# Optimization experiments

Hardware: AMD Instinct MI355X
Metric: run time of the kernel (lower is better)

The kernel has to match this reference:

```python
"""One inference step of a 2-layer hybrid chunk-causal streaming encoder trunk, run for two request groups with shared weights.

Layer pattern (l = 0..DEPTH-1), residual stream shared by all sub-layers, pre-RMSNorm before each sub-layer:
  even l: one combined input projection -> [q | k | v | u]; mixer A = sliding-window (2 previous chunks + own chunk) grouped-query attention
          with QK-norm, learned per-head sinks and the shared T5 relative-position bias, computed in banded 64-query blocks;
          mixer B = multi-scale trailing mean pooling (windows 2/4/8/16 on four channel groups of u) minus the token, per-group
          linear map, per-channel scale; outputs concatenated -> one output projection.
  odd l:  short gated convolution y = W_out(B * conv3(C * h)), [B|C|h] = W_in x, depthwise causal width-3 conv.
  every l: squared-ReLU MLP (hidden 4*D_MODEL).

Inputs: x_prompt (BATCH, SEQ, D_MODEL), x_sample (DEC_BATCH, DEC_SEQ, D_MODEL),
  cache_k, cache_v (N_EVEN, DEC_BATCH, WIN, KV_HEADS, HEAD_DIM) with WIN = min(WINDOW, PAST_LEN) newest post-QK-norm K/V rows,
  state_pool (N_EVEN, DEC_BATCH, POOL_HIST, POOL_WIDTH) last 15 pooling-input rows,
  state_conv (N_ODD, DEC_BATCH, CONV_HIST, D_MODEL) last 2 convolution-input rows, then the weights.
Output tuple:
  (y_prompt (BATCH, SEQ, D_MODEL), y_sample (DEC_BATCH, DEC_SEQ, D_MODEL),
   new_k_prompt, new_v_prompt (N_EVEN, BATCH, WIN, KV_HEADS, HEAD_DIM), new_pool_prompt (N_EVEN, BATCH, POOL_HIST, POOL_WIDTH),
   new_conv_prompt (N_ODD, BATCH, CONV_HIST, D_MODEL),
   new_k_sample, new_v_sample (N_EVEN, DEC_BATCH, WIN, KV_HEADS, HEAD_DIM), new_pool_sample (N_EVEN, DEC_BATCH, POOL_HIST, POOL_WIDTH),
   new_conv_sample (N_ODD, DEC_BATCH, CONV_HIST, D_MODEL))
"""
import math
import jax, jax.numpy as jnp
from jax import lax

D_MODEL = 1024
BATCH = 2
SEQ = 16384
DEPTH = 2
DEC_BATCH = 8
DEC_SEQ = 16
PAST_LEN = 1024

CHUNK = 64
N_EVEN = (DEPTH + 1) // 2
N_ODD = DEPTH // 2
N_HEADS = 8
KV_HEADS = 2
HEAD_DIM = 64
GROUP = N_HEADS // KV_HEADS
WINDOW = 128
BAND_PREV = WINDOW // CHUNK
ATTN_WIDTH = N_HEADS * HEAD_DIM
KV_WIDTH = KV_HEADS * HEAD_DIM
NUM_BUCKETS = 32
MAX_DISTANCE = 128
POOL_WINDOWS = (2, 4, 8, 16)
POOL_GROUPS = 4
POOL_WIDTH = D_MODEL // 2
POOL_GW = POOL_WIDTH // POOL_GROUPS
POOL_HIST = max(POOL_WINDOWS) - 1
EVEN_IN = ATTN_WIDTH + 2 * KV_WIDTH + POOL_WIDTH
MIX_WIDTH = ATTN_WIDTH + POOL_WIDTH
CONV_WIDTH = 3
CONV_HIST = CONV_WIDTH - 1
D_FF = 4 * D_MODEL
EPS = 1e-6
NEG_INF = -1e30


def rms_norm(x, g):
    xf = x.astype(jnp.float32)
    y = xf * lax.rsqrt(jnp.mean(xf * xf, axis=-1, keepdims=True) + EPS)
    return (y * g.astype(jnp.float32)).astype(x.dtype)


def rel_bucket(rel):
    half = NUM_BUCKETS // 2
    max_exact = half // 2
    n = jnp.abs(rel)
    large = max_exact + (jnp.log(jnp.maximum(n, 1).astype(jnp.float32) / max_exact)
                         / math.log(MAX_DISTANCE / max_exact) * (half - max_exact)).astype(jnp.int32)
    large = jnp.minimum(large, half - 1)
    return jnp.where(rel > 0, half, 0) + jnp.where(n < max_exact, n, large)


def head_bias(rel_bias, rel):
    b = rel_bias[rel_bucket(rel)].astype(jnp.float32)
    q_len, k_len = rel.shape
    return jnp.transpose(b, (2, 0, 1)).reshape(KV_HEADS, GROUP, q_len, k_len)


def sink_softmax(logits, sinks):
    s = sinks.reshape(KV_HEADS, GROUP)[:, :, None, None].astype(jnp.float32)
    m = jnp.maximum(jnp.max(logits, axis=-1, keepdims=True), s)
    e = jnp.exp(logits - m)
    return e / (jnp.sum(e, axis=-1, keepdims=True) + jnp.exp(s - m))


def banded_attention_prompt(q, k, v, sinks, rel_bias):
    B, S = q.shape[:2]
    nc = S // CHUNK
    band = (BAND_PREV + 1) * CHUNK
    qb = q.reshape(B, nc, CHUNK, KV_HEADS, GROUP, HEAD_DIM)
    pad = ((0, 0), (BAND_PREV * CHUNK, 0), (0, 0), (0, 0))
    kc = jnp.pad(k, pad).reshape(B, nc + BAND_PREV, CHUNK, KV_HEADS, HEAD_DIM)
    vc = jnp.pad(v, pad).reshape(B, nc + BAND_PREV, CHUNK, KV_HEADS, HEAD_DIM)
    kb = jnp.concatenate([kc[:, j:j + nc] for j in range(BAND_PREV + 1)], axis=2)
    vb = jnp.concatenate([vc[:, j:j + nc] for j in range(BAND_PREV + 1)], axis=2)
    logits = jnp.einsum('bnqhgd,bnkhd->bnhgqk', qb, kb).astype(jnp.float32) * (HEAD_DIM ** -0.5)
    rel = jnp.arange(band)[None, :] - BAND_PREV * CHUNK - jnp.arange(CHUNK)[:, None]
    bias = head_bias(rel_bias, rel)
    valid = (jnp.arange(nc)[:, None] - BAND_PREV + jnp.arange(band)[None, :] // CHUNK) >= 0
    logits = jnp.where(valid[None, :, None, None, None, :], logits + bias, NEG_INF)
    p = sink_softmax(logits, sinks)
    out = jnp.einsum('bnhgqk,bnkhd->bnqhgd', p.astype(v.dtype), vb)
    return out.reshape(B, S, ATTN_WIDTH)


def window_attention_sample(q, k, v, cache_k, cache_v, sinks, rel_bias):
    B, L = q.shape[:2]
    wc = cache_k.shape[1]
    k_all = jnp.concatenate([cache_k, k], axis=1)
    v_all = jnp.concatenate([cache_v, v], axis=1)
    qh = q.reshape(B, L, KV_HEADS, GROUP, HEAD_DIM)
    logits = jnp.einsum('bqhgd,bkhd->bhgqk', qh, k_all).astype(jnp.float32) * (HEAD_DIM ** -0.5)
    qpos = PAST_LEN + jnp.arange(L)
    kpos = PAST_LEN - wc + jnp.arange(wc + L)
    p = sink_softmax(logits + head_bias(rel_bias, kpos[None, :] - qpos[:, None]), sinks)
    out = jnp.einsum('bhgqk,bkhd->bqhgd', p.astype(v.dtype), v_all)
    return out.reshape(B, L, ATTN_WIDTH), k_all[:, -wc:], v_all[:, -wc:]


def multiscale_pool(u_prev, u, pos0, w_map, scale):
    B, L = u.shape[:2]
    ext = jnp.concatenate([u_prev, u], axis=1)
    cs = jnp.cumsum(ext.astype(jnp.float32), axis=1)
    cs = jnp.pad(cs, ((0, 0), (1, 0), (0, 0)))
    pos = (pos0 + jnp.arange(L)).astype(jnp.float32)[None, :, None]
    uf = u.astype(jnp.float32)
    diffs = []
    for g, w in enumerate(POOL_WINDOWS):
        sl = slice(g * POOL_GW, (g + 1) * POOL_GW)
        s = cs[:, POOL_HIST + 1:, sl] - cs[:, POOL_HIST + 1 - w:POOL_HIST + 1 - w + L, sl]
        cnt = jnp.minimum(pos + 1.0, float(w))
        diffs.append(s / cnt - uf[..., sl])
    d = jnp.stack(diffs, axis=2).astype(u.dtype)
    y = jnp.einsum('blgc,gcd->blgd', d, w_map).reshape(B, L, POOL_WIDTH) * scale
    return y, ext[:, -POOL_HIST:]


def short_conv_mixer(xn, conv_prev, w_in, w_conv, w_out):
    L = xn.shape[1]
    b, c, h = jnp.split(xn @ w_in, 3, axis=-1)
    ext = jnp.concatenate([conv_prev, c * h], axis=1)
    y = sum(w_conv[j] * ext[:, j:j + L] for j in range(CONV_WIDTH))
    return (b * y) @ w_out, ext[:, -CONV_HIST:]


def sq_relu_mlp(xn, w1, w2):
    return jnp.square(jax.nn.relu(xn @ w1)) @ w2


def trunk(x, cache_k, cache_v, st_pool, st_conv, win, pos0, weights):
    (norm_mix, norm_ffn, ffn_w1, ffn_w2, ev_w_in, ev_w_out, q_norm, k_norm, attn_sinks,
     rel_bias, pool_w, pool_scale, conv_w_in, conv_w, conv_w_out) = weights
    prompt = cache_k is None
    B, L = x.shape[:2]
    nk, nv, npool, nconv = [], [], [], []
    for l in range(DEPTH):
        i = l // 2
        xn = rms_norm(x, norm_mix[l])
        if l % 2 == 0:
            q, k, v, u = jnp.split(xn @ ev_w_in[i], [ATTN_WIDTH, ATTN_WIDTH + KV_WIDTH, ATTN_WIDTH + 2 * KV_WIDTH], axis=-1)
            q = rms_norm(q.reshape(B, L, N_HEADS, HEAD_DIM), q_norm[i])
            k = rms_norm(k.reshape(B, L, KV_HEADS, HEAD_DIM), k_norm[i])
            v = v.reshape(B, L, KV_HEADS, HEAD_DIM)
            if prompt:
                a = banded_attention_prompt(q, k, v, attn_sinks[i], rel_bias)
                k_new, v_new = k[:, -win:], v[:, -win:]
                u_prev = jnp.zeros((B, POOL_HIST, POOL_WIDTH), u.dtype)
            else:
                a, k_new, v_new = window_attention_sample(q, k, v, cache_k[i], cache_v[i], attn_sinks[i], rel_bias)
                u_prev = st_pool[i]
            p, pool_new = multiscale_pool(u_prev, u, pos0, pool_w[i], pool_scale[i])
            y = jnp.concatenate([a, p], axis=-1) @ ev_w_out[i]
            nk.append(k_new); nv.append(v_new); npool.append(pool_new)
        else:
            conv_prev = jnp.zeros((B, CONV_HIST, D_MODEL), x.dtype) if prompt else st_conv[i]
            y, conv_new = short_conv_mixer(xn, conv_prev, conv_w_in[i], conv_w[i], conv_w_out[i])
            nconv.append(conv_new)
        x = x + y
        x = x + sq_relu_mlp(rms_norm(x, norm_ffn[l]), ffn_w1[l], ffn_w2[l])
    return x, jnp.stack(nk), jnp.stack(nv), jnp.stack(npool), jnp.stack(nconv)


def setup_inputs(seed: int = 0) -> dict:
    key = jax.random.key(seed)
    ks = jax.random.split(key, 24)
    f32 = jnp.float32
    nrm = lambda k, shape, s: jax.random.normal(k, shape, f32) * s
    win = min(WINDOW, PAST_LEN)
    return {
        'x_prompt': nrm(ks[0], (BATCH, SEQ, D_MODEL), 1.0),
        'x_sample': nrm(ks[1], (DEC_BATCH, DEC_SEQ, D_MODEL), 1.0),
        'cache_k': nrm(ks[2], (N_EVEN, DEC_BATCH, win, KV_HEADS, HEAD_DIM), 1.0),
        'cache_v': nrm(ks[3], (N_EVEN, DEC_BATCH, win, KV_HEADS, HEAD_DIM), 1.0),
        'state_pool': nrm(ks[4], (N_EVEN, DEC_BATCH, POOL_HIST, POOL_WIDTH), 1.0),
        'state_conv': nrm(ks[5], (N_ODD, DEC_BATCH, CONV_HIST, D_MODEL), 1.0),
        'norm_mix': 1.0 + nrm(ks[6], (DEPTH, D_MODEL), 0.05),
        'norm_ffn': 1.0 + nrm(ks[7], (DEPTH, D_MODEL), 0.05),
        'ffn_w1': nrm(ks[8], (DEPTH, D_MODEL, D_FF), D_MODEL ** -0.5),
        'ffn_w2': nrm(ks[9], (DEPTH, D_FF, D_MODEL), D_FF ** -0.5),
        'ev_w_in': nrm(ks[10], (N_EVEN, D_MODEL, EVEN_IN), D_MODEL ** -0.5),
        'ev_w_out': nrm(ks[11], (N_EVEN, MIX_WIDTH, D_MODEL), MIX_WIDTH ** -0.5),
        'q_norm': 1.0 + nrm(ks[12], (N_EVEN, HEAD_DIM), 0.05),
        'k_norm': 1.0 + nrm(ks[13], (N_EVEN, HEAD_DIM), 0.05),
        'attn_sinks': nrm(ks[14], (N_EVEN, N_HEADS), 0.5),
        'rel_bias': nrm(ks[15], (NUM_BUCKETS, N_HEADS), 0.5),
        'pool_w': nrm(ks[16], (N_EVEN, POOL_GROUPS, POOL_GW, POOL_GW), POOL_GW ** -0.5),
        'pool_scale': 1.0 + nrm(ks[17], (N_EVEN, POOL_WIDTH), 0.1),
        'conv_w_in': nrm(ks[18], (N_ODD, D_MODEL, 3 * D_MODEL), D_MODEL ** -0.5),
        'conv_w': nrm(ks[19], (N_ODD, CONV_WIDTH, D_MODEL), 0.5),
        'conv_w_out': nrm(ks[20], (N_ODD, D_MODEL, D_MODEL), D_MODEL ** -0.5),
    }


def reference(x_prompt, x_sample, cache_k, cache_v, state_pool, state_conv, norm_mix, norm_ffn, ffn_w1, ffn_w2,
              ev_w_in, ev_w_out, q_norm, k_norm, attn_sinks, rel_bias, pool_w, pool_scale, conv_w_in, conv_w, conv_w_out):
    weights = (norm_mix, norm_ffn, ffn_w1, ffn_w2, ev_w_in, ev_w_out, q_norm, k_norm, attn_sinks,
               rel_bias, pool_w, pool_scale, conv_w_in, conv_w, conv_w_out)
    win = cache_k.shape[2]
    y_prompt, k_p, v_p, pool_p, conv_p = trunk(x_prompt, None, None, None, None, win, 0, weights)
    y_sample, k_s, v_s, pool_s, conv_s = trunk(x_sample, cache_k, cache_v, state_pool, state_conv, win, PAST_LEN, weights)
    return (y_prompt, y_sample, k_p, v_p, pool_p, conv_p, k_s, v_s, pool_s, conv_s)
```

## Files before the change

kernel.hip:

```cpp
#include <hip/hip_runtime.h>
#include <cstdio>
#include <cstdint>

#define LAS __attribute__((address_space(3)))
#define GAS __attribute__((address_space(1)))
typedef unsigned short bf16;
typedef short bf16x8 __attribute__((ext_vector_type(8)));
typedef short s16x4 __attribute__((ext_vector_type(4)));
typedef float f32x2 __attribute__((ext_vector_type(2)));
typedef float f32x4 __attribute__((ext_vector_type(4)));
typedef float f32x16 __attribute__((ext_vector_type(16)));
typedef unsigned u32x2 __attribute__((ext_vector_type(2)));
typedef unsigned u32x4 __attribute__((ext_vector_type(4)));
typedef __bf16 bf16x2_t __attribute__((ext_vector_type(2)));

#ifndef MK_N_LAUNCHES
#define MK_N_LAUNCHES 1
#endif
constexpr int NPH = 11;
constexpr int N_LAUNCHES = MK_N_LAUNCHES;
static_assert(N_LAUNCHES == 1 || N_LAUNCHES == NPH, "MK_N_LAUNCHES is 1 or 11");

constexpr int DM = 1024, SEQ = 16384, NBATCH = 2, MPR = NBATCH * SEQ, MSR = 128, MT = MPR + MSR, NTILE = 128;
constexpr int EVIN = 1280, DFF = 4096, CIN = 3072;
constexpr float EPS = 1e-6f, LOG2E = 1.4426950408889634f, QSCALE = 0.125f * 1.4426950408889634f;
constexpr size_t O_YP = 0, O_YS = 33554432, O_KP = 33685504, O_VP = 33718272, O_PP = 33751040, O_CP = 33766400, O_KS = 33770496, O_VS = 33901568, O_PS = 34032640, O_CS = 34094080, O_END = 34110464;
constexpr size_t KiB = 1024, MiB = 1024 * 1024;
constexpr size_t WS_CTL = 0, CTL_ZERO_BYTES = 256 * KiB;
constexpr size_t WS_RINV0 = 256 * KiB;
constexpr size_t WS_SS = 512 * KiB;
constexpr size_t WS_POOLW = 2816 * KiB;
constexpr size_t WS_WIN = 3 * MiB;
constexpr size_t WS_WOUT = WS_WIN + 2560 * KiB;
constexpr size_t WS_W1 = WS_WOUT + 2 * MiB;
constexpr size_t WS_W2 = WS_W1 + 8 * MiB;
constexpr size_t WS_WCIN = WS_W2 + 8 * MiB;
constexpr size_t WS_WCOUT = WS_WCIN + 6 * MiB;
constexpr size_t WS_S0 = 32 * MiB;
constexpr size_t WS_S1 = WS_S0 + 65 * MiB;
constexpr size_t WS_QKVU = WS_S1 + 65 * MiB;
constexpr size_t WS_H = WS_QKVU + 81 * MiB;
constexpr size_t WS_W2B = WS_H + 257 * MiB;
constexpr size_t WS_END = WS_W2B + 8 * MiB;
static_assert(WS_WCOUT + 2 * MiB <= WS_S0 && (size_t)MT * 2048 <= 65 * MiB && (size_t)MT * 2560 <= 81 * MiB && (size_t)MT * 8192 <= 257 * MiB && WS_END <= 512 * MiB, "ws map");
static_assert(WS_SS + (size_t)MT * 64 + 128 * 32 * 4 <= WS_POOLW, "ws map ss (+ the sample rows' 32-slot table behind it)");
constexpr int CW_BAR = 4096;

__device__ __forceinline__ unsigned pk2(float lo, float hi) { f32x2 v = {lo, hi}; bf16x2_t b = __builtin_convertvector(v, bf16x2_t); return __builtin_bit_cast(unsigned, b); }
__device__ __forceinline__ u32x4 pk8(f32x4 a, f32x4 b) { u32x4 w; w.x = pk2(a[0], a[1]); w.y = pk2(a[2], a[3]); w.z = pk2(b[0], b[1]); w.w = pk2(b[2], b[3]); return w; }
__device__ __forceinline__ float bf_lo(unsigned w) { return __uint_as_float(w << 16); }
__device__ __forceinline__ float bf_hi(unsigned w) { return __uint_as_float(w & 0xffff0000u); }
__device__ __forceinline__ float sq4(f32x4 v) { return (v[0] * v[0] + v[1] * v[1]) + (v[2] * v[2] + v[3] * v[3]); }
__device__ __forceinline__ float wave_sum(float v) {
#pragma unroll
    for (int o = 1; o < 64; o <<= 1) v += __shfl_xor(v, o);
    return v;
}
__device__ __forceinline__ size_t be_off(size_t r, int c) { return (r >> 8) * (size_t)(256 * 2048) + (size_t)(c >> 5) * 8192 + (r & 255) * 32 + (c & 31); }
#define LDS_WAIT() asm volatile("s_waitcnt lgkmcnt(0)" ::: "memory")
#define VM_WAIT() asm volatile("s_waitcnt vmcnt(0)" ::: "memory")

namespace pg8 {
constexpr size_t WS_H_OFF = WS_H, WS_S0_OFF = WS_S0, WS_SS_OFF = WS_SS;
constexpr int RVT_UNITS_ = 12;
constexpr int BM = 256, BK = 64, HALF = 128, HTB = HALF * BK * 2, STAGE_BYTES = 8 * HTB, NXCD = 8, WGM = 8;
__host__ __device__ __forceinline__ int lds_byte(int r, int c) { const int st = (r >> 4) * 2 + (c >> 5), rr = r & 15, cc = c & 31, ob = rr * 64 + cc * 2; return st * 1024 + (ob ^ (((ob >> 9) & 1) << 5)); }
__host__ __device__ __forceinline__ void stage_rc(int b, int& R, int& C) { const int st = b / 1024, sb = b % 1024, swz = sb ^ (((sb >> 9) & 1) << 5); R = (st >> 1) * 16 + swz / 64; C = (st & 1) * 32 + (swz % 64) / 2; }
__host__ __device__ __forceinline__ int perm32(int rho) { const int n = rho >> 4, i = rho & 15; return 8 * (i >> 2) + 4 * n + (i & 3); }
struct Unit { int pm, pn, idx; };
struct StaticOrder {
    int nM, nN, nwg, G, c;
    __device__ void init(int nM_, int nN_, int G_, int c_) { nM = nM_; nN = nN_; nwg = nM * nN; G = G_; c = c_; }
    __device__ bool next(int i, Unit& u) const {
        const long L = (long)i * G + c; if (L >= nwg) return false;
        int wgid = (int)L; { const int q = nwg / NXCD, r = nwg % NXCD, xcd = wgid % NXCD, off = wgid / NXCD; wgid = (xcd < r ? xcd * (q + 1) : r * (q + 1) + (xcd - r) * q) + off; }
        const int nig = WGM * nN, gid = wgid / nig, fm = gid * WGM, gsz = (nM - fm) < WGM ? (nM - fm) : WGM;
        u.pm = fm + ((wgid % nig) % gsz); u.pn = (wgid % nig) / gsz; return true;
    }
};
template <int K> struct MapPlain {
    static constexpr int BMODE = 0; static constexpr bool ATILE = false;
    const char* A; const char* Bt;
    __device__ __forceinline__ void ptrs(const Unit& u, const char*& a, size_t& aH, const char*& b, size_t& bH) const {
        a = A + (size_t)u.pm * 256 * K * 2; aH = (size_t)128 * K * 2;
        b = Bt + (size_t)u.pn * 256 * K * 2; bH = (size_t)128 * K * 2; }
};
template <int K> struct MapHead {
    static constexpr int BMODE = 1; static constexpr bool ATILE = false;
    const char* A; const char* Bt;
    __device__ __forceinline__ void ptrs(const Unit& u, const char*& a, size_t& aH, const char*& b, size_t& bH) const {
        a = A + (size_t)u.pm * 256 * K * 2; aH = (size_t)128 * K * 2;
        b = Bt + (size_t)u.pn * 256 * K * 2; bH = (size_t)32 * K * 2; }
};
template <int K> struct MapHeadAT {
    static constexpr int BMODE = 1; static constexpr bool ATILE = true;
    const char* A; const char* Bt;
    __device__ __forceinline__ void ptrs(const Unit& u, const char*& a, size_t& aH, const char*& b, size_t& bH) const {
        a = A + (size_t)u.pm * 256 * K * 2; aH = (size_t)128 * 32 * 2;
        b = Bt + (size_t)u.pn * 256 * K * 2; bH = (size_t)32 * K * 2; }
};
template <int K> struct MapConvIn {
    static constexpr int BMODE = 0; static constexpr bool ATILE = false;
    const char* A; const char* Bt;
    __device__ __forceinline__ void ptrs(const Unit& u, const char*& a, size_t& aH, const char*& b, size_t& bH) const {
        a = A + (size_t)u.pm * 256 * K * 2; aH = (size_t)128 * K * 2;
        if (u.pn < 4) { b = Bt + (size_t)u.pn * 256 * K * 2; bH = (size_t)128 * K * 2; }
        else { b = Bt + (size_t)(1024 + 128 * (u.pn - 4)) * K * 2; bH = (size_t)1024 * K * 2; } }
};

template <int K> struct MapConvE {
    static constexpr int BMODE = 0; static constexpr bool ATILE = false;
    const char* A; const char* Bt;
    __device__ __forceinline__ void ptrs(const Unit& u, const char*& a, size_t& aH, const char*& b, size_t& bH) const {
        a = A + (size_t)u.pm * 256 * K * 2; aH = (size_t)128 * K * 2;
        b = Bt + (size_t)(1024 + 128 * u.pn) * K * 2; bH = (size_t)1024 * K * 2; }
};

template <int K, class Epi, class Map>
__device__ __forceinline__ void gemm_phase(LAS unsigned char* lds, const Map& MPp, const StaticOrder& S, const Epi& E) {
    int tid = threadIdx.x; asm volatile("" : "+v"(tid));
    const int wid = __builtin_amdgcn_readfirstlane(tid >> 6), lane = tid & 63, wr = wid >> 2, wc = wid & 3, fr = lane & 15, fq = lane >> 4;
    constexpr int nt = K / BK;
    unsigned voffA[2], voffB[2];
#pragma unroll
    for (int i = 0; i < 2; ++i) { int R, C; stage_rc(tid * 16 + i * 8192, R, C);
        const int Rb = (Map::BMODE == 1) ? (64 * (R >> 5) + perm32(R & 31)) : ((R & ~31) + perm32(R & 31));
        voffA[i] = Map::ATILE ? (unsigned)((C >> 5) * 8192 + R * 32 + (C & 31)) * 2u : (unsigned)(R * K + C) * 2u; voffB[i] = (unsigned)(Rb * K + C) * 2u; }
    const size_t kstep = (size_t)(BK * 2), kstepA = Map::ATILE ? (size_t)(256 * 64 * 2) : (size_t)(BK * 2);
    const unsigned ldsw = (unsigned)wid * 1024u;
    const int aoff = lds_byte(wr * 64 + fr, fq * 8), boff = lds_byte(wc * 32 + fr, fq * 8);
#define PG8_SA(b, h) (((b) * 2 + (h)) * HTB)
#define PG8_SB(b, h) ((4 + (b) * 2 + (h)) * HTB)
#define PG8_STAGE(bufoff, gbase, voff) do { _Pragma("unroll") for (int _i = 0; _i < 2; ++_i) \
        __builtin_amdgcn_global_load_lds((const unsigned*)((const char*)(gbase) + (voff)[_i]), (LAS unsigned*)(lds + (bufoff) + ldsw + _i * 8192), 16, 0, 0); } while (0)
#define PG8_LDA(dst, b, h) do { _Pragma("unroll") for (int m = 0; m < 4; ++m) _Pragma("unroll") for (int k = 0; k < 2; ++k) dst[m][k] = *(const LAS bf16x8*)(lds + PG8_SA(b, h) + aoff + m * 2048 + k * 1024); } while (0)
#define PG8_LDB(dst, b, h) do { _Pragma("unroll") for (int n = 0; n < 2; ++n) _Pragma("unroll") for (int k = 0; k < 2; ++k) dst[n][k] = *(const LAS bf16x8*)(lds + PG8_SB(b, h) + boff + n * 2048 + k * 1024); } while (0)
#define PG8_MMA(ai, bj, At, Bt) do { __builtin_amdgcn_s_setprio(1); _Pragma("unroll") for (int m = 0; m < 4; ++m) _Pragma("unroll") for (int n = 0; n < 2; ++n) _Pragma("unroll") for (int k = 0; k < 2; ++k) \
        acc[ai][bj][m][n] = __builtin_amdgcn_mfma_f32_16x16x32_bf16(Bt[n][k], At[m][k], acc[ai][bj][m][n], 0, 0, 0); __builtin_amdgcn_s_setprio(0); } while (0)
#define PG8_WAIT_V(n) asm volatile("s_waitcnt vmcnt(" #n ")" ::: "memory")
#define PG8_WAIT_L(n) asm volatile("s_waitcnt lgkmcnt(" #n ")" ::: "memory")
#define PG8_BAR __builtin_amdgcn_s_barrier()
#define PG8_SCHED __builtin_amdgcn_sched_barrier(0)
    Unit cur, nxt; int ui = 0; cur.idx = 0;
    if (!S.next(0, cur)) return;
    f32x4 acc[2][2][4][2];
#pragma unroll
    for (int a = 0; a < 2; ++a)
#pragma unroll
        for (int b = 0; b < 2; ++b)
#pragma unroll
            for (int m = 0; m < 4; ++m)
#pragma unroll
                for (int n = 0; n < 2; ++n) acc[a][b][m][n] = (f32x4){0.f, 0.f, 0.f, 0.f};
    bf16x8 At[4][2], B0[2][2], B1[2][2];
    const char* cA; const char* cB; size_t cAH, cBH;
    MPp.ptrs(cur, cA, cAH, cB, cBH);
    PG8_STAGE(PG8_SB(0, 0), cB, voffB); PG8_STAGE(PG8_SB(0, 1), cB + cBH, voffB); PG8_STAGE(PG8_SA(0, 0), cA, voffA); PG8_STAGE(PG8_SA(0, 1), cA + cAH, voffA);
    if (wr == 1) PG8_BAR;
    PG8_WAIT_V(2); PG8_BAR;
    PG8_STAGE(PG8_SB(1, 0), cB + kstep, voffB); PG8_STAGE(PG8_SA(1, 0), cA + kstepA, voffA); PG8_STAGE(PG8_SB(1, 1), cB + cBH + kstep, voffB);
    PG8_WAIT_V(6); PG8_BAR;
    for (;;) {
        const bool has_next = S.next(ui + 1, nxt); nxt.idx = ui + 1;
        const char* nA = cA; const char* nB = cB; size_t nAH = cAH, nBH = cBH;
        if (has_next) MPp.ptrs(nxt, nA, nAH, nB, nBH);
        for (int t = 0; t < nt; t += 2) {
            const bool last = (t == nt - 2);
            const char* a1 = cA + (size_t)(t + 1) * kstepA;
            const char* a2 = last ? nA : cA + (size_t)(t + 2) * kstepA; const char* b2 = last ? nB : cB + (size_t)(t + 2) * kstep;
            const size_t a2H = last ? nAH : cAH, b2H = last ? nBH : cBH;
            const char* a3 = a2 + kstepA; const char* b3 = b2 + kstep;
            PG8_LDB(B0, 0, 0); PG8_LDB(B1, 0, 1); PG8_SCHED; PG8_LDA(At, 0, 0); PG8_STAGE(PG8_SA(1, 1), a1 + cAH, voffA);
            PG8_WAIT_V(8); PG8_WAIT_L(0); PG8_BAR; PG8_MMA(0, 0, At, B0); PG8_MMA(0, 1, At, B1); PG8_BAR; PG8_SCHED;
            PG8_LDA(At, 0, 1); PG8_STAGE(PG8_SB(0, 0), b2, voffB); PG8_STAGE(PG8_SB(0, 1), b2 + b2H, voffB); PG8_STAGE(PG8_SA(0, 0), a2, voffA);
            PG8_WAIT_V(8); PG8_WAIT_L(0); PG8_BAR; PG8_MMA(1, 0, At, B0); PG8_MMA(1, 1, At, B1); PG8_BAR; PG8_SCHED;
            PG8_LDB(B0, 1, 0); PG8_LDB(B1, 1, 1); PG8_SCHED; PG8_LDA(At, 1, 0); PG8_STAGE(PG8_SA(0, 1), a2 + a2H, voffA);
            PG8_WAIT_V(8); PG8_WAIT_L(0); PG8_BAR; PG8_MMA(0, 0, At, B0); PG8_MMA(0, 1, At, B1); PG8_BAR; PG8_SCHED;
            PG8_LDA(At, 1, 1); PG8_STAGE(PG8_SB(1, 0), b3, voffB); PG8_STAGE(PG8_SB(1, 1), b3 + b2H, voffB); PG8_STAGE(PG8_SA(1, 0), a3, voffA);
            PG8_WAIT_V(8); PG8_WAIT_L(0); PG8_BAR; PG8_MMA(1, 0, At, B0); PG8_MMA(1, 1, At, B1); PG8_BAR; PG8_SCHED;
        }
        if (wr == 0) PG8_BAR;
        E(acc, cur, wr, wc, fr, fq);
        if (!has_next) break;
#pragma unroll
        for (int a = 0; a < 2; ++a)
#pragma unroll
            for (int b = 0; b < 2; ++b)
#pragma unroll
                for (int m = 0; m < 4; ++m)
#pragma unroll
                    for (int n = 0; n < 2; ++n) acc[a][b][m][n] = (f32x4){0.f, 0.f, 0.f, 0.f};
        cur = nxt; cA = nA; cB = nB; cAH = nAH; cBH = nBH; ++ui;
        if (wr == 1) PG8_BAR;
    }
    PG8_WAIT_V(0);
    PG8_BAR;
#undef PG8_SA
#undef PG8_SB
#undef PG8_STAGE
#undef PG8_LDA
#undef PG8_LDB
#undef PG8_MMA
#undef PG8_WAIT_V
#undef PG8_WAIT_L
#undef PG8_BAR
#undef PG8_SCHED
}

typedef const f32x4 (&AccRef)[2][2][4][2];
struct EpiInProj {
    bf16* QKVU; const float* rinv0; const float* qn; const float* kn; float* out;
    __device__ __forceinline__ void operator()(AccRef acc, const Unit& u, int wr, int wc, int fr, int fq) const {
        asm volatile("" : "+v"(fr), "+v"(fq));
        const int pn = u.pn;
        const int cb = 256 * pn + 64 * wc;
        const int kind = pn < 2 ? 0 : (pn == 2 ? (wc < 2 ? 1 : 2) : 3);
        const int g = wc & 1;
        f32x4 gv[2][2];
#pragma unroll
        for (int bj = 0; bj < 2; ++bj)
#pragma unroll
            for (int n = 0; n < 2; ++n) gv[bj][n] = (f32x4){1.f, 1.f, 1.f, 1.f};
        if (kind <= 1) { const float* gp = kind == 0 ? qn : kn; const float sc = kind == 0 ? QSCALE : 1.f;
#pragma unroll
            for (int bj = 0; bj < 2; ++bj)
#pragma unroll
                for (int n = 0; n < 2; ++n) gv[bj][n] = *(const f32x4*)(gp + 32 * bj + 8 * fq + 4 * n) * sc; }
        float rvs[2][4];
#pragma unroll
        for (int ai = 0; ai < 2; ++ai)
#pragma unroll
            for (int m = 0; m < 4; ++m) rvs[ai][m] = rinv0[256 * u.pm + 128 * ai + 64 * wr + 16 * m + fr];
#pragma unroll
        for (int ai = 0; ai < 2; ++ai) {
#pragma unroll
            for (int m = 0; m < 4; ++m) {
                const int rt = 128 * ai + 64 * wr + 16 * m + fr; const int r = 256 * u.pm + rt;
                const float rv = rvs[ai][m];
                f32x4 v[2][2];
#pragma unroll
                for (int bj = 0; bj < 2; ++bj)
#pragma unroll
                    for (int n = 0; n < 2; ++n) v[bj][n] = acc[ai][bj][m][n] * rv;
                if (kind <= 1) {
                    float ss = (sq4(v[0][0]) + sq4(v[0][1])) + (sq4(v[1][0]) + sq4(v[1][1]));
                    ss += __shfl_xor(ss, 16); ss += __shfl_xor(ss, 32);
                    const float rn = rsqrtf(ss * (1.0f / 64.0f) + EPS);
#pragma unroll
                    for (int bj = 0; bj < 2; ++bj)
#pragma unroll
                        for (int n = 0; n < 2; ++n) v[bj][n] = v[bj][n] * rn * gv[bj][n];
                }
                bf16* rowp = QKVU + (size_t)r * EVIN + cb + 8 * fq;
#pragma unroll
                for (int bj = 0; bj < 2; ++bj) *(u32x4*)(rowp + 32 * bj) = pk8(v[bj][0], v[bj][1]);
                if (kind == 1 || kind == 2) {
                    float* dst = nullptr;
                    if (ai == 1 && (u.pm & 63) == 63) { const int bb = u.pm >> 6, j = rt - 128; dst = out + (kind == 1 ? O_KP : O_VP) + ((size_t)(bb * 128 + j) * 2 + g) * 64; }
                    if (dst) {
#pragma unroll
                        for (int bj = 0; bj < 2; ++bj)
#pragma unroll
                            for (int n = 0; n < 2; ++n) *(f32x4*)(dst + 32 * bj + 8 * fq + 4 * n) = v[bj][n]; }
                } else if (kind == 3) {
                    const int ucol = 256 * (pn - 3) + 64 * wc + 8 * fq;
                    float* dst = nullptr;
                    if (ai == 1 && (u.pm & 63) == 63 && rt >= 241) { const int bb = u.pm >> 6; dst = out + O_PP + (size_t)(bb * 15 + rt - 241) * 512 + ucol; }
                    if (dst) {
#pragma unroll
                        for (int bj = 0; bj < 2; ++bj)
#pragma unroll
                            for (int n = 0; n < 2; ++n) *(f32x4*)(dst + 32 * bj + 4 * n) = v[bj][n]; }
                }
            }
        }
    }
};
__device__ __forceinline__ f32x4 bf4_lo(u32x4 w) { return (f32x4){bf_lo(w.x), bf_hi(w.x), bf_lo(w.y), bf_hi(w.y)}; }
__device__ __forceinline__ f32x4 bf4_hi(u32x4 w) { return (f32x4){bf_lo(w.z), bf_hi(w.z), bf_lo(w.w), bf_hi(w.w)}; }
template <int MODE> struct EpiResid {
    const float* xin_f; bf16* XR; float* SS; float* yout;
    __device__ __forceinline__ void operator()(AccRef acc, const Unit& u, int wr, int wc, int fr, int fq) const {
        asm volatile("" : "+v"(fr), "+v"(fq));
        const int c0 = 256 * u.pn + 64 * wc + 8 * fq;
        const size_t rbase = (size_t)256 * u.pm + 64 * wr + fr;
        if (MODE == 0) {
#pragma unroll
            for (int ai = 0; ai < 2; ++ai) {
                f32x4 xr[4][2][2];
#pragma unroll
                for (int m = 0; m < 4; ++m)
#pragma unroll
                    for (int bj = 0; bj < 2; ++bj) { const float* p = xin_f + (rbase + 128 * ai + 16 * m) * DM + c0 + 32 * bj; xr[m][bj][0] = *(const f32x4*)p; xr[m][bj][1] = *(const f32x4*)(p + 4); }
#pragma unroll
                for (int m = 0; m < 4; ++m) { const size_t r = rbase + 128 * ai + 16 * m; float ss = 0.f;
#pragma unroll
                    for (int bj = 0; bj < 2; ++bj) { const f32x4 v0 = acc[ai][bj][m][0] + xr[m][bj][0], v1 = acc[ai][bj][m][1] + xr[m][bj][1]; ss += sq4(v0) + sq4(v1);
                        *(u32x4*)(XR + r * DM + c0 + 32 * bj) = pk8(v0, v1); }
                    ss += __shfl_xor(ss, 16); ss += __shfl_xor(ss, 32); if (fq == 0) SS[r * 16 + 4 * u.pn + wc] = ss; }
            }
        } else {
            u32x4 xr[2][4][2];
#pragma unroll
            for (int ai = 0; ai < 2; ++ai)
#pragma unroll
                for (int m = 0; m < 4; ++m)
#pragma unroll
                    for (int bj = 0; bj < 2; ++bj) xr[ai][m][bj] = *(const u32x4*)(XR + (rbase + 128 * ai + 16 * m) * DM + c0 + 32 * bj);
#pragma unroll
            for (int ai = 0; ai < 2; ++ai)
#pragma unroll
                for (int m = 0; m < 4; ++m) { const size_t r = rbase + 128 * ai + 16 * m; float ss = 0.f;
#pragma unroll
                    for (int bj = 0; bj < 2; ++bj) { const f32x4 v0 = acc[ai][bj][m][0] + bf4_lo(xr[ai][m][bj]), v1 = acc[ai][bj][m][1] + bf4_hi(xr[ai][m][bj]);
                        if (MODE == 1) { ss += sq4(v0) + sq4(v1); *(u32x4*)(XR + r * DM + c0 + 32 * bj) = pk8(v0, v1); }
                        else { float* yp = yout + r * DM + c0 + 32 * bj; *(f32x4*)yp = v0; *(f32x4*)(yp + 4) = v1; } }
                    if (MODE == 1) { ss += __shfl_xor(ss, 16); ss += __shfl_xor(ss, 32); if (fq == 0) SS[r * 16 + 4 * u.pn + wc] = ss; } }
        }
    }
};
__device__ __forceinline__ float row_rinv(const float* SS, size_t r, int fq) {
    const f32x4 s4 = *(const f32x4*)(SS + r * 16 + 4 * fq); float s = (s4[0] + s4[1]) + (s4[2] + s4[3]);
    s += __shfl_xor(s, 16); s += __shfl_xor(s, 32);
    return rsqrtf(s * (1.0f / 1024.0f) + EPS);
}
__device__ __forceinline__ void rows_rinv(const float* SS, size_t rbase, int fq, float (&rv)[2][4]) {
    f32x4 s4[2][4];
#pragma unroll
    for (int ai = 0; ai < 2; ++ai)
#pragma unroll
        for (int m = 0; m < 4; ++m) s4[ai][m] = *(const f32x4*)(SS + (rbase + 128 * ai + 16 * m) * 16 + 4 * fq);
#pragma unroll
    for (int ai = 0; ai < 2; ++ai)
#pragma unroll
        for (int m = 0; m < 4; ++m) { float t = (s4[ai][m][0] + s4[ai][m][1]) + (s4[ai][m][2] + s4[ai][m][3]); t += __shfl_xor(t, 16); t += __shfl_xor(t, 32); rv[ai][m] = rsqrtf(t * (1.0f / 1024.0f) + EPS); }
}
struct EpiUp {
    bf16* H; const LAS float* rvt; const float* SS;
    __device__ __forceinline__ void operator()(AccRef acc, const Unit& u, int wr, int wc, int fr, int fq) const {
        asm volatile("" : "+v"(fr), "+v"(fq));
        const int c0 = 256 * u.pn + 64 * wc + 8 * fq;
        float rvs[2][4];
        if (u.idx < RVT_UNITS_) {
#pragma unroll
            for (int ai = 0; ai < 2; ++ai)
#pragma unroll
                for (int m = 0; m < 4; ++m) rvs[ai][m] = rvt[u.idx * 256 + 128 * ai + 64 * wr + 16 * m + fr];
        } else rows_rinv(SS, (size_t)256 * u.pm + 64 * wr + fr, fq, rvs);
#pragma unroll
        for (int ai = 0; ai < 2; ++ai) {
#pragma unroll
            for (int m = 0; m < 4; ++m) {
                const size_t r = (size_t)256 * u.pm + 128 * ai + 64 * wr + 16 * m + fr;
                const float rv = rvs[ai][m];
#pragma unroll
                for (int bj = 0; bj < 2; ++bj) {
                    f32x4 v0 = acc[ai][bj][m][0] * rv, v1 = acc[ai][bj][m][1] * rv;
#pragma unroll
                    for (int i = 0; i < 4; ++i) { const float a = fmaxf(v0[i], 0.f), b = fmaxf(v1[i], 0.f); v0[i] = a * a; v1[i] = b * b; }
                    __builtin_nontemporal_store(pk8(v0, v1), (u32x4*)(H + (size_t)u.pm * 256 * DFF + (size_t)(8 * u.pn + 2 * wc + bj) * 8192 + (size_t)(128 * ai + 64 * wr + 16 * m + fr) * 32 + 8 * fq));
                }
            }
        }
    }
};
struct EpiConvE {
    bf16* BE; const LAS float* rvt; const float* SS; float* out;
    __device__ __forceinline__ void operator()(AccRef acc, const Unit& u, int wr, int wc, int fr, int fq) const {
        asm volatile("" : "+v"(fr), "+v"(fq));
        float rvs[2][4];
        if (u.idx < RVT_UNITS_) {
#pragma unroll
            for (int ai = 0; ai < 2; ++ai)
#pragma unroll
                for (int m = 0; m < 4; ++m) rvs[ai][m] = rvt[u.idx * 256 + 128 * ai + 64 * wr + 16 * m + fr];
        } else rows_rinv(SS, (size_t)256 * u.pm + 64 * wr + fr, fq, rvs);
        const int ch0 = 128 * u.pn + 32 * wc + 8 * fq;
#pragma unroll
        for (int ai = 0; ai < 2; ++ai) {
#pragma unroll
            for (int m = 0; m < 4; ++m) {
                const int rt = 128 * ai + 64 * wr + 16 * m + fr; const size_t r = (size_t)256 * u.pm + rt;
                const float rv = rvs[ai][m];
                const f32x4 e0 = (acc[ai][0][m][0] * rv) * (acc[ai][1][m][0] * rv), e1 = (acc[ai][0][m][1] * rv) * (acc[ai][1][m][1] * rv);
                *(u32x4*)(BE + be_off(r, 1024 + ch0)) = pk8(e0, e1);
                float* dst = nullptr;
                if (ai == 1 && (u.pm & 63) == 63 && rt >= 254) { const int bb = u.pm >> 6; dst = out + O_CP + (size_t)(bb * 2 + rt - 254) * 1024 + ch0; }
                if (dst) { *(f32x4*)dst = e0; *(f32x4*)(dst + 4) = e1; }
            }
        }
    }
};
struct EpiConvB {
    unsigned char* ws; const float* cw; const LAS float* rvt;
    __device__ __forceinline__ void operator()(AccRef acc, const Unit& u, int wr, int wc, int fr, int fq) const {
        asm volatile("" : "+v"(fr), "+v"(fq));
        const bf16* BE = (const bf16*)(ws + WS_H_OFF); bf16* S0 = (bf16*)(ws + WS_S0_OFF);
        const LAS float* rvp = rvt + (u.idx < RVT_UNITS_ ? u.idx : 0) * 256 + 64 * wr + fr;
        const unsigned rb = 256u * (unsigned)u.pm + 64u * (unsigned)wr + (unsigned)fr;
#pragma unroll
        for (int bj = 0; bj < 2; ++bj) {
            const int ch0 = 256 * u.pn + 128 * bj + 32 * wc + 8 * fq;
            const u32x4 W0 = pk8(*(const f32x4*)(cw + ch0), *(const f32x4*)(cw + ch0 + 4)), W1 = pk8(*(const f32x4*)(cw + DM + ch0), *(const f32x4*)(cw + DM + ch0 + 4)),
                        W2 = pk8(*(const f32x4*)(cw + 2 * DM + ch0), *(const f32x4*)(cw + 2 * DM + ch0 + 4));
            u32x4 ec[3], en[3];
#define ECB_OFF(r_) ((((r_) >> 8) * (unsigned)(256 * 2048) + (unsigned)((1024 + ch0) >> 5) * 8192u + ((r_) & 255u) * 32u + (unsigned)(ch0 & 31)) * 2u)
#define ECB_LD(e_, k_) { const unsigned r_ = rb + 128u * ((k_) >> 2) + 16u * ((k_) & 3); const unsigned pos_ = r_ & (unsigned)(SEQ - 1); \
                e_[0] = *(const u32x4*)((const char*)BE + ECB_OFF(r_)); \
                { const unsigned r1_ = pos_ >= 1u ? r_ - 1u : r_; e_[1] = *(const u32x4*)((const char*)BE + ECB_OFF(r1_)); } \
                { const unsigned r2_ = pos_ >= 2u ? r_ - 2u : r_; e_[2] = *(const u32x4*)((const char*)BE + ECB_OFF(r2_)); } }
            ECB_LD(ec, 0)
#pragma unroll
            for (int k = 0; k < 8; ++k) {
                if (k + 1 < 8) ECB_LD(en, k + 1)
                const int ai = k >> 2, m = k & 3; const unsigned r = rb + 128u * ai + 16u * m; const unsigned pos = r & (unsigned)(SEQ - 1);
                const f32x4 z4 = {0.f, 0.f, 0.f, 0.f};
                const f32x4 e0a = bf4_lo(ec[0]), e0b = bf4_hi(ec[0]);
                const f32x4 e1a = pos >= 1u ? bf4_lo(ec[1]) : z4, e1b = pos >= 1u ? bf4_hi(ec[1]) : z4;
                const f32x4 e2a = pos >= 2u ? bf4_lo(ec[2]) : z4, e2b = pos >= 2u ? bf4_hi(ec[2]) : z4;
                const f32x4 ya = bf4_lo(W0) * e2a + bf4_lo(W1) * e1a + bf4_lo(W2) * e0a, yb = bf4_hi(W0) * e2b + bf4_hi(W1) * e1b + bf4_hi(W2) * e0b;
                const float rv = (u.idx < RVT_UNITS_) ? rvp[128 * ai + 16 * m] : row_rinv((const float*)(ws + WS_SS_OFF), (size_t)r, fq);
                *(u32x4*)((char*)S0 + (r * (unsigned)DM + (unsigned)ch0) * 2u) = pk8((acc[ai][bj][m][0] * rv) * ya, (acc[ai][bj][m][1] * rv) * yb);
#pragma unroll
                for (int q = 0; q < 3; ++q) ec[q] = en[q];
            }
#undef ECB_LD
#undef ECB_OFF
        }
    }
};
}


template <int K, int NF, int KS, class BRow, class Epi>
__device__ __forceinline__ void sample_gemm(LAS unsigned char* lds, const bf16* As, const int n_items, const int first, const int stride, const BRow& brow, const Epi& E, int lane, const int wave) {
    asm volatile("" : "+v"(lane));
    const int fr = lane & 15, fq = lane >> 4;
    constexpr int KQ = K / KS, UPI = (KS == 4) ? 4 : 8;
    for (int un = first; un < n_items * UPI; un += stride) {
        const int item = (KS == 4) ? (un >> 2) : (un >> 3), rg = (KS == 4) ? (un & 3) : ((un >> 1) & 3), mf = (KS == 4) ? (wave & 1) : (un & 1), kq = (KS == 4) ? (wave >> 1) : wave, mfs = (KS == 4) ? mf : 0;
        const int row = 32 * rg + 16 * mf + fr;
        const bf16* ap = As + (size_t)row * K + kq * KQ + 8 * fq;
        const bf16* bp[NF];
#pragma unroll
        for (int nf = 0; nf < NF; ++nf) bp[nf] = brow(item, nf) + (size_t)fr * K + kq * KQ + 8 * fq;
        f32x4 acc[NF];
#pragma unroll
        for (int nf = 0; nf < NF; ++nf) acc[nf] = (f32x4){0.f, 0.f, 0.f, 0.f};
        typename Epi::Pre pre = {};
        if (kq == 0) pre = E.pre(item, row, fr, fq);
#pragma unroll 8
        for (int ks = 0; ks < KQ / 32; ++ks) {
            const bf16x8 a = *(const bf16x8*)(ap + 32 * ks);
#pragma unroll
            for (int nf = 0; nf < NF; ++nf) { const bf16x8 b = *(const bf16x8*)(bp[nf] + 32 * ks); acc[nf] = __builtin_amdgcn_mfma_f32_16x16x32_bf16(b, a, acc[nf], 0, 0, 0); }
        }
        LAS f32x4* red = (LAS f32x4*)lds;
        if (kq > 0) {
#pragma unroll
            for (int nf = 0; nf < NF; ++nf) red[(((kq - 1) * 2 + mfs) * 64 + lane) * NF + nf] = acc[nf]; }
        __syncthreads();
        if (kq == 0) {
#pragma unroll
            for (int q = 0; q < KS - 1; ++q)
#pragma unroll
                for (int nf = 0; nf < NF; ++nf) acc[nf] += red[((q * 2 + mfs) * 64 + lane) * NF + nf];
            E(item, row, fr, fq, acc, pre);
        }
        __syncthreads();
    }
}
struct BRowPlain { const bf16* Bt; int K, NF; __device__ __forceinline__ const bf16* operator()(int item, int nf) const { return Bt + (size_t)(item * NF + nf) * 16 * K; } };
struct BRowConvIn { const bf16* Bt; __device__ __forceinline__ const bf16* operator()(int item, int nf) const { return Bt + (size_t)(1024 * nf + 16 * item) * DM; } };
struct SEpiInProj {
    bf16* QKVU; const float* rinv0; const float* qn; const float* kn; float* out;
    struct Pre { float rv; };
    __device__ __forceinline__ Pre pre(int item, int row, int fr, int fq) const { Pre p; p.rv = rinv0[(size_t)MPR + row]; return p; }
    __device__ __forceinline__ void operator()(int item, int row, int fr, int fq, f32x4 (&acc)[4], const Pre& pr) const {
        const int kind = item < 8 ? 0 : (item < 10 ? 1 : (item < 12 ? 2 : 3)), g = item & 1;
        const size_t r = (size_t)MPR + row; const float rv = pr.rv;
        f32x4 v[4];
#pragma unroll
        for (int nf = 0; nf < 4; ++nf) v[nf] = acc[nf] * rv;
        if (kind <= 1) {
            float ss = (sq4(v[0]) + sq4(v[1])) + (sq4(v[2]) + sq4(v[3]));
            ss += __shfl_xor(ss, 16); ss += __shfl_xor(ss, 32);
            const float rn = rsqrtf(ss * (1.0f / 64.0f) + EPS) * (kind == 0 ? QSCALE : 1.f); const float* gp = (kind == 0 ? qn : kn) + 4 * fq;
#pragma unroll
            for (int nf = 0; nf < 4; ++nf) v[nf] = v[nf] * rn * *(const f32x4*)(gp + 16 * nf);
        }
        bf16* rowp = QKVU + r * EVIN + 64 * item + 4 * fq;
#pragma unroll
        for (int nf = 0; nf < 4; ++nf) { u32x2 w; w.x = pk2(v[nf][0], v[nf][1]); w.y = pk2(v[nf][2], v[nf][3]); *(u32x2*)(rowp + 16 * nf) = w; }
        const int b = row >> 4, i16 = row & 15;
        float* dst = nullptr;
        if (kind == 1 || kind == 2) dst = out + (kind == 1 ? O_KS : O_VS) + ((size_t)(b * 128 + 112 + i16) * 2 + g) * 64 + 4 * fq;
        else if (kind == 3 && i16 >= 1) dst = out + O_PS + (size_t)(b * 15 + i16 - 1) * 512 + 64 * (item - 12) + 4 * fq;
        if (dst) {
#pragma unroll
            for (int nf = 0; nf < 4; ++nf) *(f32x4*)(dst + 16 * nf) = v[nf]; }
    }
};
template <int MODE, int NF> struct SEpiResid {
    const float* xin_f; bf16* XR; float* SSS; float* yout;
    struct Pre { u32x2 w[NF]; };
    __device__ __forceinline__ Pre pre(int item, int row, int fr, int fq) const { Pre p;
#pragma unroll
        for (int nf = 0; nf < NF; ++nf) p.w[nf] = *(const u32x2*)(XR + ((size_t)MPR + row) * DM + 16 * NF * item + 4 * fq + 16 * nf);
        return p; }
    __device__ __forceinline__ void operator()(int item, int row, int fr, int fq, f32x4 (&acc)[NF], const Pre& pr) const {
        const size_t r = (size_t)MPR + row; const int c = 16 * NF * item + 4 * fq;
        float ss = 0.f;
#pragma unroll
        for (int nf = 0; nf < NF; ++nf) {
            f32x4 x;
            if (MODE == 0) x = *(const f32x4*)(xin_f + (size_t)row * DM + c + 16 * nf);
            else { const u32x2 w = pr.w[nf]; x[0] = bf_lo(w.x); x[1] = bf_hi(w.x); x[2] = bf_lo(w.y); x[3] = bf_hi(w.y); }
            const f32x4 v = acc[nf] + x;
            if (MODE == 2) *(f32x4*)(yout + (size_t)row * DM + c + 16 * nf) = v;
            else { ss += sq4(v); u32x2 w; w.x = pk2(v[0], v[1]); w.y = pk2(v[2], v[3]); *(u32x2*)(XR + r * DM + c + 16 * nf) = w; }
        }
        if (MODE != 2) { static_assert(MODE == 2 || NF == 2, "32-slot layout"); ss += __shfl_xor(ss, 16); ss += __shfl_xor(ss, 32); if (fq == 0) SSS[row * 32 + item] = ss; }
    }
};
struct SRowPre { f32x4 a, b; };
__device__ __forceinline__ SRowPre srow_pre(const float* SSS, int row, int fq) { SRowPre p; p.a = *(const f32x4*)(SSS + row * 32 + 8 * fq); p.b = *(const f32x4*)(SSS + row * 32 + 8 * fq + 4); return p; }
__device__ __forceinline__ float srow_rinv(const SRowPre& p) {
    float s = ((p.a[0] + p.a[1]) + (p.a[2] + p.a[3])) + ((p.b[0] + p.b[1]) + (p.b[2] + p.b[3]));
    s += __shfl_xor(s, 16); s += __shfl_xor(s, 32);
    return rsqrtf(s * (1.0f / 1024.0f) + EPS);
}
struct SEpiUp {
    bf16* H; const float* SS;
    typedef SRowPre Pre;
    __device__ __forceinline__ Pre pre(int item, int row, int fr, int fq) const { return srow_pre(SS, row, fq); }
    __device__ __forceinline__ void operator()(int item, int row, int fr, int fq, f32x4 (&acc)[4], const Pre& pr) const {
        const size_t r = (size_t)MPR + row; const float rv = srow_rinv(pr);
#pragma unroll
        for (int nf = 0; nf < 4; ++nf) { f32x4 v = acc[nf] * rv;
#pragma unroll
            for (int i = 0; i < 4; ++i) { const float a = fmaxf(v[i], 0.f); v[i] = a * a; }
            u32x2 w; w.x = pk2(v[0], v[1]); w.y = pk2(v[2], v[3]); *(u32x2*)(H + r * DFF + 64 * item + 16 * nf + 4 * fq) = w; }
    }
};
struct SEpiConvIn {
    bf16* BE; const float* SS; float* out;
    typedef SRowPre Pre;
    __device__ __forceinline__ Pre pre(int item, int row, int fr, int fq) const { return srow_pre(SS, row, fq); }
    __device__ __forceinline__ void operator()(int item, int row, int fr, int fq, f32x4 (&acc)[3], const Pre& pr) const {
        const size_t r = (size_t)MPR + row; const float rv = srow_rinv(pr);
        const int ch0 = 16 * item + 4 * fq;
        { const f32x4 v = acc[0] * rv; u32x2 w; w.x = pk2(v[0], v[1]); w.y = pk2(v[2], v[3]); *(u32x2*)(BE + r * 2048 + ch0) = w; }
        const f32x4 e = (acc[1] * rv) * (acc[2] * rv);
        u32x2 w; w.x = pk2(e[0], e[1]); w.y = pk2(e[2], e[3]); *(u32x2*)(BE + r * 2048 + 1024 + ch0) = w;
        const int b = row >> 4, i16 = row & 15;
        if (i16 >= 14) *(f32x4*)(out + O_CS + (size_t)(b * 2 + i16 - 14) * 1024 + ch0) = e;
    }
};

#define XB_TMO      128
#define XB_XCNT(j)  (256  + 64 * (j))
#define XB_XSUB(j)  (1280 + 64 * (j))
#define XB_XGEN(j)  (2304 + 64 * (j))
#define XB_TOP      3328
#define XB_TOPGEN   3392
#define XCD_BAR_WORDS 3456
#define XB_SPIN_CAP (1u << 18)
__device__ __forceinline__ unsigned xb_ld(unsigned* p)              { return __hip_atomic_load(p, __ATOMIC_RELAXED, __HIP_MEMORY_SCOPE_AGENT); }
__device__ __forceinline__ unsigned xb_add(unsigned* p, unsigned v) { return __hip_atomic_fetch_add(p, v, __ATOMIC_RELAXED, __HIP_MEMORY_SCOPE_AGENT); }
__device__ __forceinline__ unsigned xb_xcc_id() { return (unsigned)__builtin_amdgcn_s_getreg((3 << 11) | 20) & 0xFu; }
#define XB_SPIN(cond, bar) do { unsigned _sp = 0; while (cond) { __builtin_amdgcn_s_sleep(1); \
    if ((++_sp & 255u) == 0u) { if (xb_ld(&(bar)[XB_TMO])) break; if (_sp > XB_SPIN_CAP) { atomicAdd(&(bar)[XB_TMO], 1u); break; } } } } while (0)
struct XcdBarrier { unsigned* bar; unsigned x; volatile LAS unsigned* st; };
__device__ __forceinline__ XcdBarrier xcd_barrier_post(unsigned* bar, volatile LAS unsigned* st) {
    XcdBarrier b; b.bar = bar; b.x = xb_xcc_id(); b.st = st;
    if (threadIdx.x == 0) (void)xb_add(&bar[XB_XCNT(b.x)], 1u);
    return b;
}
__device__ __forceinline__ void xcd_barrier_complete(unsigned* bar, unsigned x, unsigned& nloc, unsigned& nx) {
    const unsigned G = gridDim.x * gridDim.y * gridDim.z;
    unsigned sum, cnt, mine, sp = 0u;
    for (;;) {
        sum = 0u; cnt = 0u; mine = 0u;
#pragma unroll
        for (unsigned j = 0; j < 16; ++j) { const unsigned c = xb_ld(&bar[XB_XCNT(j)]); sum += c; cnt += (c > 0u) ? 1u : 0u; mine = (j == x) ? c : mine; }
        if (sum == G) break;
        __builtin_amdgcn_s_sleep(1);
        if ((++sp & 255u) == 0u) { if (xb_ld(&bar[XB_TMO])) break; if (sp > XB_SPIN_CAP) { atomicAdd(&bar[XB_TMO], 1u); break; } }
    }
    nloc = mine > 0u ? mine : 1u; nx = cnt > 0u ? cnt : 1u;
}
__device__ __forceinline__ void xcd_barrier(const XcdBarrier& b) {
    asm volatile("s_waitcnt vmcnt(0)" ::: "memory");
    __syncthreads();
    if (threadIdx.x == 0) {
        unsigned* bar = b.bar; asm volatile("" : "+s"(bar));
        __builtin_amdgcn_s_waitcnt(0);
        unsigned nloc = b.st[0], nx = b.st[1];
        if (nloc == 0u) { xcd_barrier_complete(bar, b.x, nloc, nx); b.st[0] = nloc; b.st[1] = nx; }
        const unsigned old = xb_add(&bar[XB_XSUB(b.x)], 1u);
        const unsigned gen = old / nloc;
        if (old + 1u == (gen + 1u) * nloc) {
            __builtin_amdgcn_fence(__ATOMIC_RELEASE, "agent");
            asm volatile("s_waitcnt vmcnt(0)" ::: "memory");
            const unsigned og = xb_add(&bar[XB_TOP], 1u);
            const unsigned tg = og / nx;
            __builtin_amdgcn_fence(__ATOMIC_ACQUIRE, "agent");
            if (og + 1u == (tg + 1u) * nx) xb_add(&bar[XB_TOPGEN], 1u);
            else XB_SPIN(xb_ld(&bar[XB_TOPGEN]) == tg, bar);
            xb_add(&bar[XB_XGEN(b.x)], 1u);
            asm volatile("s_waitcnt vmcnt(0)" ::: "memory");
        } else {
            __builtin_amdgcn_fence(__ATOMIC_ACQUIRE, "agent");
            XB_SPIN(xb_ld(&bar[XB_XGEN(b.x)]) == gen, bar);
            asm volatile("s_waitcnt vmcnt(0)" ::: "memory");
        }
    }
    __syncthreads();
}

constexpr int RING_OFF = 0, RING_BYTES = 131072;
constexpr int LDSCTL_OFF = RING_BYTES, MISC_OFF = LDSCTL_OFF + 320;
constexpr int RVT_OFF = LDSCTL_OFF + 512, RVT_UNITS = pg8::RVT_UNITS_;
constexpr int LDS_BYTES = 147456;
constexpr int AT_KL = 0, AT_VL = 24576, AT_BIAS = 49152, AT_WSF = 57344, AT_OST = 59392;
constexpr int PL_D = 0, PL_W = 32768;

__device__ __forceinline__ void build_row_scales(LAS unsigned char* lds, const pg8::StaticOrder& S, const float* SS) {
    int tid = threadIdx.x; asm volatile("" : "+v"(tid));
    LAS float* tab = (LAS float*)(lds + RVT_OFF);
    const int half = tid >> 8, t = tid & 255;
    for (int i0 = 0; i0 < RVT_UNITS; i0 += 4) {
        f32x4 p[2][4]; bool ok[2];
#pragma unroll
        for (int j = 0; j < 2; ++j) { pg8::Unit u; ok[j] = S.next(i0 + 2 * j + half, u); const size_t r = ok[j] ? (size_t)256 * u.pm + t : 0;
#pragma unroll
            for (int q = 0; q < 4; ++q) p[j][q] = *(const f32x4*)(SS + r * 16 + 4 * q); }
#pragma unroll
        for (int j = 0; j < 2; ++j) if (ok[j]) { const f32x4 a = (p[j][0] + p[j][1]) + (p[j][2] + p[j][3]); tab[(i0 + 2 * j + half) * 256 + t] = rsqrtf(((a[0] + a[1]) + (a[2] + a[3])) * (1.0f / 1024.0f) + EPS); }
        pg8::Unit u2; if (!S.next(i0 + 4, u2)) break;
    }
    __syncthreads();
}

template <bool GAIN>
__device__ __forceinline__ void transpose_item(const float* W, int K, int N, bf16* WT, const float* gain, LAS float* scr, int item, int lane) {
    const int nblk = N / 32, kb = item / nblk, nb = item % nblk, k0 = 64 * kb, n0 = 32 * nb;
    float wv[32];
    const float* wp = W + (size_t)(k0 + (lane >> 5)) * N + n0 + (lane & 31);
#pragma unroll
    for (int i = 0; i < 32; ++i) wv[i] = wp[(size_t)(2 * i) * N];
    float gl = 1.f; if (GAIN) gl = gain[k0 + lane];
#pragma unroll
    for (int i = 0; i < 32; ++i) { const int kk = 2 * i + (lane >> 5); const float gk = GAIN ? __shfl(gl, kk) : 1.f; scr[kk * 33 + (lane & 31)] = wv[i] * gk; }
    LDS_WAIT(); asm volatile("" ::: "memory");
    const int c = lane & 7;
#pragma unroll
    for (int j = 0; j < 4; ++j) { const int n = (lane >> 3) + 8 * j; const LAS float* s = scr + (8 * c) * 33 + n;
        u32x4 o; o.x = pk2(s[0 * 33], s[1 * 33]); o.y = pk2(s[2 * 33], s[3 * 33]); o.z = pk2(s[4 * 33], s[5 * 33]); o.w = pk2(s[6 * 33], s[7 * 33]);
        *(u32x4*)(WT + (size_t)(n0 + n) * K + k0 + 8 * c) = o; }
    LDS_WAIT(); asm volatile("" ::: "memory");
}

__device__ __forceinline__ int crow(int r, int hi) { return (r & 3) + 8 * (r >> 2) + 4 * hi; }
__device__ __forceinline__ void pv64(f32x16* o, int vb, bf16x8 pa0, bf16x8 pa1, bf16x8 pa2, bf16x8 pa3) {
#pragma unroll
    for (int d0 = 0; d0 < 2; ++d0) { s16x4 lo[4], hi[4];
#pragma unroll
        for (int ks = 0; ks < 4; ++ks) {
            asm volatile("ds_read_b64_tr_b16 %0,%1 offset:%c2" : "=&v"(lo[ks]) : "v"(vb), "i"(d0 * 4096 + ks * 1024) : "memory");
            asm volatile("ds_read_b64_tr_b16 %0,%1 offset:%c2" : "=&v"(hi[ks]) : "v"(vb), "i"(d0 * 4096 + ks * 1024 + 512) : "memory"); }
        asm volatile("s_waitcnt lgkmcnt(0)" ::: "memory"); __builtin_amdgcn_sched_barrier(0);
#define PK(k) (bf16x8){lo[k][0], lo[k][1], lo[k][2], lo[k][3], hi[k][0], hi[k][1], hi[k][2], hi[k][3]}
        o[d0] = __builtin_amdgcn_mfma_f32_32x32x16_bf16(pa0, PK(0), o[d0], 0, 0, 0);
        o[d0] = __builtin_amdgcn_mfma_f32_32x32x16_bf16(pa1, PK(1), o[d0], 0, 0, 0);
        o[d0] = __builtin_amdgcn_mfma_f32_32x32x16_bf16(pa2, PK(2), o[d0], 0, 0, 0);
        o[d0] = __builtin_amdgcn_mfma_f32_32x32x16_bf16(pa3, PK(3), o[d0], 0, 0, 0);
#undef PK
    }
}
__device__ __forceinline__ void attn_unit(LAS unsigned char* lds, const bf16* QKVU, bf16* MIX, const float* cache_k, const float* cache_v, const float* sinks,
                                          const int samp, const int b, const int c, const int g, const int wid) {
    int tid = threadIdx.x; asm volatile("" : "+v"(tid)); const int lane = tid & 63;
    LAS unsigned char* kl = lds + AT_KL; LAS unsigned char* vl = lds + AT_VL;
    u32x4 kvr[3], vvr[3];
    if (!samp) {
#pragma unroll
        for (int i = 0; i < 3; ++i) {
            const int p = tid + 512 * i, key = p >> 3, ch = p & 7;
            long t = 64 * (c - 2) + key; if (t < 0) t = 0;
            const bf16* rowp = QKVU + ((size_t)b * SEQ + (size_t)t) * EVIN;
            kvr[i] = *(const u32x4*)(rowp + 512 + 64 * g + 8 * ch); vvr[i] = *(const u32x4*)(rowp + 640 + 64 * g + 8 * ch);
        }
    } else {
        f32x4 ck[2][2], cv[2][2];
#pragma unroll
        for (int i = 0; i < 2; ++i) { const int p = tid + 512 * i, key = p >> 3, ch = p & 7; const size_t o = ((size_t)(b * 128 + key) * 2 + g) * 64 + 8 * ch;
            ck[i][0] = *(const f32x4*)(cache_k + o); ck[i][1] = *(const f32x4*)(cache_k + o + 4); cv[i][0] = *(const f32x4*)(cache_v + o); cv[i][1] = *(const f32x4*)(cache_v + o + 4); }
        { const int p = tid + 1024, key = p >> 3, ch = p & 7; const int kk = key < 144 ? key - 128 : 0;
          const bf16* rowp = QKVU + (size_t)(MPR + 16 * b + kk) * EVIN;
          kvr[2] = *(const u32x4*)(rowp + 512 + 64 * g + 8 * ch); vvr[2] = *(const u32x4*)(rowp + 640 + 64 * g + 8 * ch);
          if (key >= 144) { kvr[2] = (u32x4){0u, 0u, 0u, 0u}; vvr[2] = kvr[2]; } }
#pragma unroll
        for (int i = 0; i < 2; ++i) { kvr[i] = pk8(ck[i][0], ck[i][1]); vvr[i] = pk8(cv[i][0], cv[i][1]); }
    }
#pragma unroll
    for (int i = 0; i < 3; ++i) {
        const int p = tid + 512 * i, key = p >> 3, ch = p & 7;
        *(LAS u32x4*)(kl + (key >> 6) * 8192 + ch * 1024 + (key & 63) * 16) = kvr[i];
        *(LAS u32x4*)(vl + (key >> 6) * 8192 + (ch >> 2) * 4096 + ((key & 63) >> 4) * 1024 + (key & 15) * 64 + (ch & 3) * 16) = vvr[i];
    }
    const int hl = wid >> 1, qh = wid & 1, r32 = lane & 31, hi = lane >> 5, head = 4 * g + hl;
    const int q = samp ? (r32 & 15) : (32 * qh + r32);
    const size_t qrow = samp ? (size_t)(MPR + 16 * b + (r32 & 15)) : ((size_t)b * SEQ + 64 * c + q);
    const bf16* qp = QKVU + qrow * EVIN + 64 * head + 8 * hi;
    bf16x8 qr[4];
#pragma unroll
    for (int d0 = 0; d0 < 4; ++d0) qr[d0] = *(const bf16x8*)(qp + 16 * d0);
    __syncthreads();
    const LAS float* bt = (const LAS float*)(lds + AT_BIAS) + head * 256 + 63 - q;
    f32x16 p[6];
#pragma unroll
    for (int kt = 0; kt < 6; ++kt)
#pragma unroll
        for (int r = 0; r < 16; ++r) p[kt][r] = bt[32 * kt + crow(r, hi)];
#pragma unroll
    for (int kt = 0; kt < 6; ++kt) {
        const LAS unsigned char* kb = kl + (kt >> 1) * 8192 + hi * 1024 + ((kt & 1) * 32 + r32) * 16;
#pragma unroll
        for (int d0 = 0; d0 < 4; ++d0) { const bf16x8 kf = *(const LAS bf16x8*)(kb + d0 * 2048); p[kt] = __builtin_amdgcn_mfma_f32_32x32x16_bf16(kf, qr[d0], p[kt], 0, 0, 0); }
    }
    const int j0 = samp ? 0 : (c >= 2 ? 0 : 128 - 64 * c), j1 = samp ? 144 : 192;
    if (j0 > 0 || j1 < 192) {
#pragma unroll
        for (int kt = 0; kt < 6; ++kt)
#pragma unroll
            for (int r = 0; r < 16; ++r) { const int j = 32 * kt + crow(r, hi); if (j < j0 || j >= j1) p[kt][r] = -1e30f; }
    }
    const float sk = sinks[head] * LOG2E;
    float mx = sk;
#pragma unroll
    for (int kt = 0; kt < 6; ++kt)
#pragma unroll
        for (int r = 0; r < 16; ++r) mx = fmaxf(mx, p[kt][r]);
    mx = fmaxf(mx, __shfl_xor(mx, 32));
    float sum = 0.f;
#pragma unroll
    for (int kt = 0; kt < 6; ++kt)
#pragma unroll
        for (int r = 0; r < 16; ++r) { const float e = __builtin_amdgcn_exp2f(p[kt][r] - mx); p[kt][r] = e; sum += e; }
    sum += __shfl_xor(sum, 32);
    const float inv = 1.0f / (sum + __builtin_amdgcn_exp2f(sk - mx));
    f32x16 o[2]; o[0] = f32x16{}; o[1] = f32x16{};
    const int vb0 = (int)(unsigned)(uintptr_t)vl + ((lane >> 4) & 1) * 32 + (lane & 3) * 8 + (4 * hi + ((lane & 15) >> 2)) * 64;
#pragma unroll
    for (int t = 0; t < 3; ++t) {
        const f32x16& pa = p[2 * t]; const f32x16& pb = p[2 * t + 1];
        const u32x4 w0 = {pk2(pa[0], pa[1]), pk2(pa[2], pa[3]), pk2(pa[4], pa[5]), pk2(pa[6], pa[7])}, w1 = {pk2(pa[8], pa[9]), pk2(pa[10], pa[11]), pk2(pa[12], pa[13]), pk2(pa[14], pa[15])};
        const u32x4 w2 = {pk2(pb[0], pb[1]), pk2(pb[2], pb[3]), pk2(pb[4], pb[5]), pk2(pb[6], pb[7])}, w3 = {pk2(pb[8], pb[9]), pk2(pb[10], pb[11]), pk2(pb[12], pb[13]), pk2(pb[14], pb[15])};
        pv64(o, vb0 + t * 8192, __builtin_bit_cast(bf16x8, w0), __builtin_bit_cast(bf16x8, w1), __builtin_bit_cast(bf16x8, w2), __builtin_bit_cast(bf16x8, w3));
    }
    int lane2 = threadIdx.x & 63; asm volatile("" : "+v"(lane2));
    const int r32b = lane2 & 31, hib = lane2 >> 5;
    LAS float* wsf = (LAS float*)(lds + AT_WSF) + wid * 64;
    if (hib == 0) wsf[r32b] = inv;
    LDS_WAIT(); __builtin_amdgcn_wave_barrier();
    float rli[16];
#pragma unroll
    for (int r = 0; r < 16; ++r) rli[r] = wsf[crow(r, hib)];
    LAS bf16* stg = (LAS bf16*)(lds + AT_OST) + wid * 2048;
#pragma unroll
    for (int r = 0; r < 16; ++r) { const int orow = crow(r, hib);
#pragma unroll
        for (int d0 = 0; d0 < 2; ++d0) stg[orow * 64 + d0 * 32 + r32b] = (bf16)(pk2(o[d0][r] * rli[r], 0.f) & 0xffffu); }
    LDS_WAIT(); __builtin_amdgcn_wave_barrier();
#pragma unroll
    for (int i = 0; i < 4; ++i) { const int row = i * 8 + (lane2 >> 3), ch = lane2 & 7; const u32x4 v = *(const LAS u32x4*)(stg + row * 64 + ch * 8);
        if (!samp) *(u32x4*)(MIX + ((size_t)b * SEQ + 64 * c + 32 * qh + row) * DM + 64 * head + ch * 8) = v;
        else if (qh == 0 && row < 16) *(u32x4*)(MIX + (size_t)(MPR + 16 * b + row) * DM + 64 * head + ch * 8) = v; }
    __syncthreads();
}

template <int W> __device__ __forceinline__ void pool_group(LAS unsigned char* dt, const float (&x0)[31], const float (&x1)[31], const int pos0, const bool fixed_cnt, const int lane) {
    float s0 = 0.f, s1 = 0.f;
#pragma unroll
    for (int k = 1; k < W; ++k) { s0 += x0[15 - k]; s1 += x1[15 - k]; }
#pragma unroll
    for (int i = 0; i < 16; ++i) {
        s0 += x0[15 + i]; s1 += x1[15 + i];
        const int pos = pos0 + i; const float cnt = fixed_cnt ? (float)W : (float)((pos + 1) < W ? (pos + 1) : W);
        const float ic = 1.0f / cnt;
        const float d0 = s0 * ic - x0[15 + i], d1 = s1 * ic - x1[15 + i];
        *(LAS unsigned*)(dt + i * 256 + ((((lane >> 2) ^ i) & 15) << 4) + (lane & 3) * 4) = pk2(d0, d1);
        s0 -= x0[15 + i - (W - 1)]; s1 -= x1[15 + i - (W - 1)];
    }
}
template <bool WLDS>
__device__ __forceinline__ void pool_item(LAS unsigned char* lds, const bf16* QKVU, bf16* MIX, const float* state_pool, const bf16* POOLW, const float* pool_scale,
                                          const int samp, const size_t row0  , const int sb  , const int g, const int wid) {
    int lane = threadIdx.x & 63; asm volatile("" : "+v"(lane));
    LAS unsigned char* dt = lds + PL_D + wid * 4096;
    const int fr = lane & 15, fq = lane >> 4;
    const int t0 = samp ? 1024 : (int)(row0 & (SEQ - 1));
    {
        float x0[31], x1[31];
        const int col = 768 + 128 * g + 2 * lane;
        unsigned wseg[16];
#pragma unroll
        for (int e = 0; e < 16; ++e) wseg[e] = *(const unsigned*)(QKVU + (row0 + e) * EVIN + col);
        if (samp) {
            const float* sp = state_pool + (size_t)sb * 15 * 512 + 128 * g + 2 * lane;
            f32x2 hv[15];
#pragma unroll
            for (int e = 0; e < 15; ++e) hv[e] = *(const f32x2*)(sp + (size_t)e * 512);
#pragma unroll
            for (int e = 0; e < 15; ++e) { x0[e] = hv[e][0]; x1[e] = hv[e][1]; }
        } else if (t0 == 0) {
#pragma unroll
            for (int e = 0; e < 15; ++e) { x0[e] = 0.f; x1[e] = 0.f; }
        } else {
            unsigned wh[15];
#pragma unroll
            for (int e = 0; e < 15; ++e) wh[e] = *(const unsigned*)(QKVU + (row0 - 15 + e) * EVIN + col);
#pragma unroll
            for (int e = 0; e < 15; ++e) { x0[e] = bf_lo(wh[e]); x1[e] = bf_hi(wh[e]); }
        }
#pragma unroll
        for (int e = 0; e < 16; ++e) { x0[15 + e] = bf_lo(wseg[e]); x1[15 + e] = bf_hi(wseg[e]); }
        if (g == 0) pool_group<2>(dt, x0, x1, t0, samp != 0, lane);
        else if (g == 1) pool_group<4>(dt, x0, x1, t0, samp != 0, lane);
        else if (g == 2) pool_group<8>(dt, x0, x1, t0, samp != 0, lane);
        else pool_group<16>(dt, x0, x1, t0, samp != 0, lane);
    }
    LDS_WAIT(); __builtin_amdgcn_wave_barrier();
    bf16x8 wf[8][4];
    if (WLDS) {
        const LAS unsigned char* pw = lds + PL_W + (g & 1) * 32768 + fr * 256;
#pragma unroll
        for (int nf = 0; nf < 8; ++nf)
#pragma unroll
            for (int ks = 0; ks < 4; ++ks) wf[nf][ks] = *(const LAS bf16x8*)(pw + nf * 4096 + ((((4 * ks + fq) ^ fr) & 15) << 4));
    } else {
        const bf16* wp = POOLW + (size_t)g * 16384 + (size_t)fr * 128 + 8 * fq;
#pragma unroll
        for (int nf = 0; nf < 8; ++nf)
#pragma unroll
            for (int ks = 0; ks < 4; ++ks) wf[nf][ks] = *(const bf16x8*)(wp + (size_t)nf * 16 * 128 + 32 * ks);
    }
    bf16x8 af[4];
#pragma unroll
    for (int ks = 0; ks < 4; ++ks) af[ks] = *(const LAS bf16x8*)(dt + fr * 256 + ((((4 * ks + fq) ^ fr) & 15) << 4));
    const float* scp = pool_scale + 128 * g + 4 * fq;
    bf16* orow = MIX + (row0 + fr) * DM + 512 + 128 * g + 4 * fq;
#pragma unroll
    for (int nf = 0; nf < 8; ++nf) {
        f32x4 acc = {0.f, 0.f, 0.f, 0.f};
#pragma unroll
        for (int ks = 0; ks < 4; ++ks) acc = __builtin_amdgcn_mfma_f32_16x16x32_bf16(wf[nf][ks], af[ks], acc, 0, 0, 0);
        const f32x4 sc = *(const f32x4*)(scp + 16 * nf);
        acc = acc * sc;
        u32x2 w; w.x = pk2(acc[0], acc[1]); w.y = pk2(acc[2], acc[3]);
        *(u32x2*)(orow + 16 * nf) = w;
    }
    LDS_WAIT(); __builtin_amdgcn_wave_barrier();
}

template <int W> __device__ __forceinline__ void pool_seg_loads(const bf16* QKVU, const size_t row0, const int g, const int lane, unsigned (&raw)[W + 15]) {
    const bf16* p = QKVU + row0 * EVIN + 768 + 128 * g + 2 * lane;
#pragma unroll
    for (int e = 0; e < 16; ++e) raw[W - 1 + e] = *(const unsigned*)(p + (size_t)e * EVIN);
}
template <int W> __device__ __forceinline__ void pool_halo_loads(const bf16* QKVU, const size_t row0, const int g, const int lane, unsigned (&raw)[W + 15]) {
    const bf16* p = QKVU + row0 * EVIN + 768 + 128 * g + 2 * lane;
#pragma unroll
    for (int e = 0; e < W - 1; ++e) raw[e] = *(const unsigned*)(p - (size_t)(W - 1 - e) * EVIN);
}
template <int W> __device__ __forceinline__ void pool_halo_zero(unsigned (&raw)[W + 15]) {
#pragma unroll
    for (int e = 0; e < W - 1; ++e) raw[e] = 0u;
}
template <int W> __device__ __forceinline__ void pool_compute(LAS unsigned char* lds, bf16* MIX, const float* pool_scale, const unsigned (&raw)[W + 15], const size_t row0, const int t0, const int g, const int wid, const int lane) {
    LAS unsigned char* dt = lds + PL_D + wid * 4096;
    const int fr = lane & 15, fq = lane >> 4;
    float s0 = 0.f, s1 = 0.f;
#pragma unroll
    for (int e = 0; e < W - 1; ++e) { s0 += bf_lo(raw[e]); s1 += bf_hi(raw[e]); }
#pragma unroll
    for (int i = 0; i < 16; ++i) {
        const float u0 = bf_lo(raw[W - 1 + i]), u1 = bf_hi(raw[W - 1 + i]);
        s0 += u0; s1 += u1;
        const int pos = t0 + i; const float ic = 1.0f / (float)((pos + 1) < W ? (pos + 1) : W);
        *(LAS unsigned*)(dt + i * 256 + ((((lane >> 2) ^ i) & 15) << 4) + (lane & 3) * 4) = pk2(s0 * ic - u0, s1 * ic - u1);
        s0 -= bf_lo(raw[i]); s1 -= bf_hi(raw[i]);
    }
    LDS_WAIT(); __builtin_amdgcn_wave_barrier();
    bf16x8 wf[8][4];
    const LAS unsigned char* pw = lds + PL_W + (g & 1) * 32768 + fr * 256;
#pragma unroll
    for (int nf = 0; nf < 8; ++nf)
#pragma unroll
        for (int ks = 0; ks < 4; ++ks) wf[nf][ks] = *(const LAS bf16x8*)(pw + nf * 4096 + ((((4 * ks + fq) ^ fr) & 15) << 4));
    bf16x8 af[4];
#pragma unroll
    for (int ks = 0; ks < 4; ++ks) af[ks] = *(const LAS bf16x8*)(dt + fr * 256 + ((((4 * ks + fq) ^ fr) & 15) << 4));
    const float* scp = pool_scale + 128 * g + 4 * fq;
    bf16* orow = MIX + (row0 + fr) * DM + 512 + 128 * g + 4 * fq;
#pragma unroll
    for (int nf = 0; nf < 8; ++nf) {
        f32x4 acc = {0.f, 0.f, 0.f, 0.f};
#pragma unroll
        for (int ks = 0; ks < 4; ++ks) acc = __builtin_amdgcn_mfma_f32_16x16x32_bf16(wf[nf][ks], af[ks], acc, 0, 0, 0);
        const f32x4 sc = *(const f32x4*)(scp + 16 * nf);
        acc = acc * sc;
        u32x2 w; w.x = pk2(acc[0], acc[1]); w.y = pk2(acc[2], acc[3]);
        *(u32x2*)(orow + 16 * nf) = w;
    }
    LDS_WAIT(); __builtin_amdgcn_wave_barrier();
}
__device__ __forceinline__ void pool_stage_weights(LAS unsigned char* lds, const u32x4 (&wv)[8], const int t2) {
#pragma unroll
    for (int i = 0; i < 8; ++i) { const int chunk = t2 + 512 * i, row = chunk >> 4, c16 = chunk & 15; *(LAS u32x4*)(lds + PL_W + row * 256 + (((c16 ^ row) & 15) << 4)) = wv[i]; }
}
__device__ __forceinline__ void pool_unit_prompt(LAS unsigned char* lds, const bf16* QKVU, bf16* MIX, const bf16* POOLW, const float* pool_scale, const size_t row0, const int wid) {
    int t2 = threadIdx.x; asm volatile("" : "+v"(t2)); const int lane = t2 & 63;
    const int t0 = (int)(row0 & (SEQ - 1));
    u32x4 wv0[8], wv1[8];
#pragma unroll
    for (int i = 0; i < 8; ++i) wv0[i] = *(const u32x4*)(POOLW + (size_t)(t2 + 512 * i) * 8);
    unsigned r0[17], r1[19], r2[23], r3[31];
    pool_seg_loads<2>(QKVU, row0, 0, lane, r0); pool_seg_loads<4>(QKVU, row0, 1, lane, r1); pool_seg_loads<8>(QKVU, row0, 2, lane, r2); pool_seg_loads<16>(QKVU, row0, 3, lane, r3);
    if (t0 != 0) { pool_halo_loads<2>(QKVU, row0, 0, lane, r0); pool_halo_loads<4>(QKVU, row0, 1, lane, r1); pool_halo_loads<8>(QKVU, row0, 2, lane, r2); pool_halo_loads<16>(QKVU, row0, 3, lane, r3); }
    else { pool_halo_zero<2>(r0); pool_halo_zero<4>(r1); pool_halo_zero<8>(r2); pool_halo_zero<16>(r3); }
#pragma unroll
    for (int i = 0; i < 8; ++i) wv1[i] = *(const u32x4*)(POOLW + 32768 + (size_t)(t2 + 512 * i) * 8);
    pool_stage_weights(lds, wv0, t2);
    __syncthreads();
    pool_compute<2>(lds, MIX, pool_scale, r0, row0, t0, 0, wid, lane);
    pool_compute<4>(lds, MIX, pool_scale, r1, row0, t0, 1, wid, lane);
    __syncthreads();
    pool_stage_weights(lds, wv1, t2);
    __syncthreads();
    pool_compute<8>(lds, MIX, pool_scale, r2, row0, t0, 2, wid, lane);
    pool_compute<16>(lds, MIX, pool_scale, r3, row0, t0, 3, wid, lane);
    __syncthreads();
}

struct Args { const float* in[21]; float* out; unsigned char* ws; int ph_lo, ph_hi; };
static_assert(sizeof(Args) == 21 * 8 + 8 + 8 + 8, "Args has no padding");
static_assert(RVT_OFF + RVT_UNITS * 1024 <= LDS_BYTES, "row-scale table fits");

#define CAS __attribute__((address_space(4)))
__global__ void __launch_bounds__(512, 2) trunk_fwd(Args args_unused) {
    extern __shared__ __attribute__((aligned(16))) unsigned char lds_raw[];
    LAS unsigned char* lds = (LAS unsigned char*)lds_raw;
    volatile LAS unsigned* MISC = (volatile LAS unsigned*)(lds + MISC_OFF);
    const int wave = __builtin_amdgcn_readfirstlane(threadIdx.x >> 6);
    const int G = gridDim.x; const int bx = blockIdx.x; const int vcu = (G % 8 == 0) ? (bx % 8) * (G / 8) + bx / 8 : bx;
    const CAS Args* kp0 = (const CAS Args*)__builtin_amdgcn_kernarg_segment_ptr();
#define KP(name) const CAS Args* name = kp0; asm volatile("" : "+s"(name))
#define WSP(kp, off) ((kp)->ws + (off))
    for (int u = threadIdx.x; u < (LDS_BYTES - LDSCTL_OFF) / 4; u += 512) ((LAS unsigned*)(lds + LDSCTL_OFF))[u] = 0u;
    __syncthreads();
    XcdBarrier bar;
    { KP(kp); unsigned* ctl = (unsigned*)WSP(kp, WS_CTL); bar.bar = ctl + CW_BAR; bar.x = 0; bar.st = nullptr;
      if (N_LAUNCHES == 1) bar = xcd_barrier_post(ctl + CW_BAR, MISC + 8); }
#ifndef PROBE_DUP
#define PROBE_DUP (-1)
#endif
#define REP(k) for (int rep_ = 0; rep_ < ((PROBE_DUP == (k)) ? 2 : 1); ++rep_)
#define IN(k) (true)
#define PH_TID() int tid = threadIdx.x; asm volatile("" : "+v"(tid)); const int lane = tid & 63
#define SEAM(k) do { if (IN(k) && IN((k) + 1)) xcd_barrier(bar); } while (0)
    const int gw = vcu * 8 + wave, NGW = G * 8;

    REP(0) {
    if (IN(0)) {
        PH_TID(); KP(kp); unsigned char* ws = kp->ws; float* out = kp->out;
        const float* x_prompt = kp->in[0]; const float* x_sample = kp->in[1]; const float* cache_k = kp->in[2]; const float* cache_v = kp->in[3];
        const float* norm_mix = kp->in[6]; const float* norm_ffn = kp->in[7]; const float* ffn_w1 = kp->in[8]; const float* ffn_w2 = kp->in[9]; const float* ev_w_in = kp->in[10]; const float* ev_w_out = kp->in[11];
        const float* pool_w = kp->in[16]; const float* conv_w_in = kp->in[18]; const float* conv_w_out = kp->in[20];
        float* RINV0 = (float*)(ws + WS_RINV0); bf16* POOLW = (bf16*)(ws + WS_POOLW); bf16* WIN = (bf16*)(ws + WS_WIN); bf16* WOUT = (bf16*)(ws + WS_WOUT); bf16* W1 = (bf16*)(ws + WS_W1); bf16* W2 = (bf16*)(ws + WS_W2);
        bf16* WCIN = (bf16*)(ws + WS_WCIN); bf16* WCOUT = (bf16*)(ws + WS_WCOUT); bf16* S1 = (bf16*)(ws + WS_S1);
        LAS float* scr = (LAS float*)(lds + RING_OFF + wave * 16384);
        constexpr int I_IN = 16 * 40, I_OUT = 16 * 32, I_W1 = 16 * 128, I_W2 = 64 * 32, I_CIN = 16 * 96, I_COUT = 16 * 32, I_PW = 4 * 8;
        constexpr int NITEMS = I_IN + I_OUT + I_W1 + I_W2 + I_CIN + I_COUT + I_PW;
        for (int it = gw; it < NITEMS; it += NGW) {
            int r = it;
            if (r < I_IN) { transpose_item<true>(ev_w_in, DM, EVIN, WIN, norm_mix, scr, r, lane); continue; } r -= I_IN;
            if (r < I_OUT) { transpose_item<false>(ev_w_out, DM, DM, WOUT, nullptr, scr, r, lane); continue; } r -= I_OUT;
            if (r < I_W1) { transpose_item<true>(ffn_w1, DM, DFF, W1, norm_ffn, scr, r, lane); continue; } r -= I_W1;
            if (r < I_W2) { transpose_item<false>(ffn_w2, DFF, DM, W2, nullptr, scr, r, lane); continue; } r -= I_W2;
            if (r < I_CIN) { transpose_item<true>(conv_w_in, DM, CIN, WCIN, norm_mix + DM, scr, r, lane); continue; } r -= I_CIN;
            if (r < I_COUT) { transpose_item<false>(conv_w_out, DM, DM, WCOUT, nullptr, scr, r, lane); continue; } r -= I_COUT;
            { const int g = r >> 3; transpose_item<false>(pool_w + (size_t)g * 16384, 128, 128, POOLW + (size_t)g * 16384, nullptr, scr, r & 7, lane); }
        }
        for (int m = gw * 4; m < MT; m += NGW * 4) {
            const float* xr = (m < MPR) ? x_prompt + (size_t)m * DM : x_sample + (size_t)(m - MPR) * DM;
            const f32x4* x4 = (const f32x4*)xr + lane;
            f32x4 v[4][4]; float sr[4];
#pragma unroll
            for (int q = 0; q < 4; ++q)
#pragma unroll
                for (int j = 0; j < 4; ++j) v[q][j] = x4[256 * q + 64 * j];
#pragma unroll
            for (int q = 0; q < 4; ++q) { sr[q] = (sq4(v[q][0]) + sq4(v[q][1])) + (sq4(v[q][2]) + sq4(v[q][3])); }
#pragma unroll
            for (int o = 1; o < 64; o <<= 1) {
#pragma unroll
                for (int q = 0; q < 4; ++q) sr[q] += __shfl_xor(sr[q], o); }
            if (lane < 4) { const float sv = lane == 0 ? sr[0] : (lane == 1 ? sr[1] : (lane == 2 ? sr[2] : sr[3])); RINV0[m + lane] = rsqrtf(sv * (1.0f / 1024.0f) + EPS); }
#pragma unroll
            for (int q = 0; q < 4; ++q) { u32x2* o8 = (u32x2*)(S1 + (size_t)(m + q) * DM) + lane;
#pragma unroll
                for (int j = 0; j < 4; ++j) { u32x2 w; w.x = pk2(v[q][j][0], v[q][j][1]); w.y = pk2(v[q][j][2], v[q][j][3]); o8[64 * j] = w; } }
        }
        { const f32x4* ck = (const f32x4*)cache_k; const f32x4* cv = (const f32x4*)cache_v; f32x4* ok = (f32x4*)(out + O_KS); f32x4* ov = (f32x4*)(out + O_VS);
          for (int e = vcu * 512 + tid; e < 2 * 8 * 3584; e += G * 512) { const int which = e / 28672, rem = e % 28672, b = rem / 3584, i = rem % 3584;
              if (which == 0) ok[b * 4096 + i] = ck[b * 4096 + 512 + i]; else ov[b * 4096 + i] = cv[b * 4096 + 512 + i]; } }
    }
    SEAM(0);
    }

    REP(1) {
    if (IN(1)) {
        PH_TID(); KP(kp); unsigned char* ws = kp->ws; float* out = kp->out; const float* q_norm = kp->in[12]; const float* k_norm = kp->in[13];
        bf16* S1 = (bf16*)(ws + WS_S1); bf16* WIN = (bf16*)(ws + WS_WIN); bf16* QKVU = (bf16*)(ws + WS_QKVU); float* RINV0 = (float*)(ws + WS_RINV0);
        { BRowPlain br{WIN, DM, 4}; SEpiInProj SE{QKVU, RINV0, q_norm, k_norm, out};
          sample_gemm<DM, 4, 4>(lds + RING_OFF, S1 + (size_t)MPR * DM, 20, (bx + G / 2) % G, G, br, SE, lane, wave); }
        pg8::MapHead<DM> mp{(const char*)S1, (const char*)WIN}; pg8::StaticOrder S; S.init(NTILE, EVIN / 256, G, bx);
        pg8::EpiInProj E{QKVU, RINV0, q_norm, k_norm, out};
        pg8::gemm_phase<DM, pg8::EpiInProj, pg8::MapHead<DM>>(lds + RING_OFF, mp, S, E);
        { const int nun = NTILE * (EVIN / 256), rem = nun % G, nlate = (rem == 0) ? G : G - rem;
          if (rem == 0 || bx >= rem) {
              const float* norm_ffn = kp->in[7]; const float* ffn_w1 = kp->in[8]; const float* ffn_w2 = kp->in[9];
              bf16* W1B = (bf16*)(out + O_YP); bf16* W2B = (bf16*)(ws + WS_W2B);
              LAS float* scr = (LAS float*)(lds + RING_OFF + wave * 16384);
              constexpr int I_W1 = 16 * 128, I_W2 = 64 * 32;
              for (int it = ((rem == 0) ? bx : bx - rem) * 8 + wave; it < I_W1 + I_W2; it += nlate * 8) {
                  if (it < I_W1) transpose_item<true>(ffn_w1 + (size_t)DM * DFF, DM, DFF, W1B, norm_ffn + DM, scr, it, lane);
                  else transpose_item<false>(ffn_w2 + (size_t)DFF * DM, DFF, DM, W2B, nullptr, scr, it - I_W1, lane); } } }
    }
    SEAM(1);
    }

    REP(2) {
    if (IN(2)) {
        PH_TID(); KP(kp); unsigned char* ws = kp->ws; const float* cache_k = kp->in[2]; const float* cache_v = kp->in[3]; const float* state_pool = kp->in[4];
        const float* attn_sinks = kp->in[14]; const float* rel_bias = kp->in[15]; const float* pool_scale = kp->in[17];
        bf16* QKVU = (bf16*)(ws + WS_QKVU); bf16* POOLW = (bf16*)(ws + WS_POOLW);
        bf16* MIX = (bf16*)(ws + WS_S0);
        { LAS float* bt = (LAS float*)(lds + AT_BIAS);
          for (int e = tid; e < 8 * 256; e += 512) { const int h = e >> 8, idx = e & 255; float v = 0.f;
              if (idx < 255) { const int rel = idx - 191, n = rel < 0 ? -rel : rel; int bk = n < 8 ? n : (33 - __builtin_clz((unsigned)(n * n))); if (bk > 15) bk = 15; if (rel > 0) bk += 16; v = rel_bias[bk * 8 + h] * LOG2E; }
              bt[e] = v; } }
        __syncthreads();
        for (int un = vcu * 4, cnt = 0; un < 1040; ) {
            const int samp = un >= 1024 ? 1 : 0, sidx = un - 1024;
            const int ub = samp ? (sidx >> 1) : (un >> 9), ug = samp ? (sidx & 1) : ((un >> 8) & 1), uc = samp ? 0 : (un & 255);
            attn_unit(lds, QKVU, MIX, cache_k, cache_v, attn_sinks, samp, ub, uc, ug, wave);
            ++cnt;
            if (cnt < 4) ++un;
            else if (cnt == 4) un = (4 * G >= 1024) ? 1024 + vcu : 4 * G + vcu;
            else un += G;
        }
        for (int pu = vcu; pu < 256; pu += G) pool_unit_prompt(lds, QKVU, MIX, POOLW, pool_scale, (size_t)pu * 128 + wave * 16, wave);
        if (wave == 0) for (int it = (G >= 64) ? vcu - G / 2 : vcu; it >= 0 && it < 32; it += G) pool_item<false>(lds, QKVU, MIX, state_pool, POOLW, pool_scale, 1, (size_t)MPR + (it >> 2) * 16, it >> 2, it & 3, wave);
    }
    SEAM(2);
    }

    REP(3) {
    if (IN(3)) {
        PH_TID(); KP(kp); unsigned char* ws = kp->ws; float* out = kp->out; const float* x_prompt = kp->in[0]; const float* x_sample = kp->in[1];
        bf16* S0 = (bf16*)(ws + WS_S0); bf16* S1 = (bf16*)(ws + WS_S1); bf16* WOUT = (bf16*)(ws + WS_WOUT); float* SS = (float*)(ws + WS_SS); float* XP = out + O_YP; float* XS = out + O_YS;
        pg8::MapHead<DM> mp{(const char*)S0, (const char*)WOUT}; pg8::StaticOrder S; S.init(NTILE, DM / 256, G, bx);
        { BRowPlain br{WOUT, DM, 2}; SEpiResid<1, 2> SE{nullptr, S1, SS + (size_t)MT * 16, nullptr}; sample_gemm<DM, 2, 8>(lds + RING_OFF, S0 + (size_t)MPR * DM, 32, vcu, G, br, SE, lane, wave); }
        pg8::EpiResid<1> E{nullptr, S1, SS, nullptr};
        pg8::gemm_phase<DM, pg8::EpiResid<1>, pg8::MapHead<DM>>(lds + RING_OFF, mp, S, E);
    }
    SEAM(3);
    }
    REP(4) {
    if (IN(4)) {
        PH_TID(); KP(kp); unsigned char* ws = kp->ws; bf16* S1 = (bf16*)(ws + WS_S1); bf16* W1 = (bf16*)(ws + WS_W1); bf16* H = (bf16*)(ws + WS_H); float* SS = (float*)(ws + WS_SS);
        { BRowPlain br{W1, DM, 4}; SEpiUp SE{H, SS + (size_t)MT * 16}; sample_gemm<DM, 4, 4>(lds + RING_OFF, S1 + (size_t)MPR * DM, 64, vcu, G, br, SE, lane, wave); }
        pg8::MapHead<DM> mp{(const char*)S1, (const char*)W1}; pg8::StaticOrder S; S.init(NTILE, DFF / 256, G, bx);
        build_row_scales(lds, S, SS);
        pg8::EpiUp E{H, (const LAS float*)(lds + RVT_OFF), SS};
        pg8::gemm_phase<DM, pg8::EpiUp, pg8::MapHead<DM>>(lds + RING_OFF, mp, S, E);
    }
    SEAM(4);
    }
    REP(5) {
    if (IN(5)) {
        PH_TID(); KP(kp); unsigned char* ws = kp->ws; float* out = kp->out; bf16* S1 = (bf16*)(ws + WS_S1); bf16* W2 = (bf16*)(ws + WS_W2); bf16* H = (bf16*)(ws + WS_H); float* SS = (float*)(ws + WS_SS); float* XP = out + O_YP; float* XS = out + O_YS;
        pg8::MapHeadAT<DFF> mp{(const char*)H, (const char*)W2}; pg8::StaticOrder S; S.init(NTILE, DM / 256, G, bx);
        { BRowPlain br{W2, DFF, 2}; SEpiResid<1, 2> SE{nullptr, S1, SS + (size_t)MT * 16, nullptr}; sample_gemm<DFF, 2, 8>(lds + RING_OFF, H + (size_t)MPR * DFF, 32, vcu, G, br, SE, lane, wave); }
        pg8::EpiResid<1> E{nullptr, S1, SS, nullptr};
        pg8::gemm_phase<DFF, pg8::EpiResid<1>, pg8::MapHeadAT<DFF>>(lds + RING_OFF, mp, S, E);
    }
    SEAM(5);
    }
    REP(6) {
    if (IN(6)) {
        PH_TID(); KP(kp); unsigned char* ws = kp->ws; float* out = kp->out; bf16* S1 = (bf16*)(ws + WS_S1); bf16* WCIN = (bf16*)(ws + WS_WCIN); bf16* BE = (bf16*)(ws + WS_H); float* SS = (float*)(ws + WS_SS);
        pg8::MapConvE<DM> mp{(const char*)S1, (const char*)WCIN}; pg8::StaticOrder S; S.init(NTILE, 8, G, bx);
        { BRowConvIn br{WCIN}; SEpiConvIn SE{BE, SS + (size_t)MT * 16, out}; sample_gemm<DM, 3, 4>(lds + RING_OFF, S1 + (size_t)MPR * DM, 64, vcu, G, br, SE, lane, wave); }
        build_row_scales(lds, S, SS);
        pg8::EpiConvE E{BE, (const LAS float*)(lds + RVT_OFF), SS, out};
        pg8::gemm_phase<DM, pg8::EpiConvE, pg8::MapConvE<DM>>(lds + RING_OFF, mp, S, E);
    }
    SEAM(6);
    }
    REP(7) {
    if (IN(7)) {
        PH_TID(); KP(kp); unsigned char* ws = kp->ws; const float* state_conv = kp->in[5]; const float* conv_w = kp->in[19];
        bf16* S0 = (bf16*)(ws + WS_S0); bf16* S1 = (bf16*)(ws + WS_S1); bf16* WCIN = (bf16*)(ws + WS_WCIN); bf16* BE = (bf16*)(ws + WS_H); float* SS = (float*)(ws + WS_SS);
        for (int b = (G >= 8) ? vcu - (G - 8) : vcu; b >= 0 && b < 8; b += G) {
            const int cg = tid & 127, seg = tid >> 7;
            const f32x4 w0a = *(const f32x4*)(conv_w + 8 * cg), w0b = *(const f32x4*)(conv_w + 8 * cg + 4);
            const f32x4 w1a = *(const f32x4*)(conv_w + DM + 8 * cg), w1b = *(const f32x4*)(conv_w + DM + 8 * cg + 4);
            const f32x4 w2a = *(const f32x4*)(conv_w + 2 * DM + 8 * cg), w2b = *(const f32x4*)(conv_w + 2 * DM + 8 * cg + 4);
            const size_t r0 = (size_t)MPR + 16 * b + 4 * seg;
            f32x4 p2a, p2b, p1a, p1b;
            if (seg == 0) { const float* sp = state_conv + (size_t)b * 2 * DM + 8 * cg;
                p2a = *(const f32x4*)sp; p2b = *(const f32x4*)(sp + 4); p1a = *(const f32x4*)(sp + DM); p1b = *(const f32x4*)(sp + DM + 4); }
            else { const u32x4 e2 = *(const u32x4*)(BE + (r0 - 2) * 2048 + 1024 + 8 * cg), e1 = *(const u32x4*)(BE + (r0 - 1) * 2048 + 1024 + 8 * cg);
                p2a = (f32x4){bf_lo(e2.x), bf_hi(e2.x), bf_lo(e2.y), bf_hi(e2.y)}; p2b = (f32x4){bf_lo(e2.z), bf_hi(e2.z), bf_lo(e2.w), bf_hi(e2.w)};
                p1a = (f32x4){bf_lo(e1.x), bf_hi(e1.x), bf_lo(e1.y), bf_hi(e1.y)}; p1b = (f32x4){bf_lo(e1.z), bf_hi(e1.z), bf_lo(e1.w), bf_hi(e1.w)}; }
#pragma unroll
            for (int i = 0; i < 4; ++i) {
                const size_t r = r0 + i;
                const u32x4 bw = *(const u32x4*)(BE + r * 2048 + 8 * cg), ew = *(const u32x4*)(BE + r * 2048 + 1024 + 8 * cg);
                const f32x4 ea = {bf_lo(ew.x), bf_hi(ew.x), bf_lo(ew.y), bf_hi(ew.y)}, eb = {bf_lo(ew.z), bf_hi(ew.z), bf_lo(ew.w), bf_hi(ew.w)};
                const f32x4 ba = {bf_lo(bw.x), bf_hi(bw.x), bf_lo(bw.y), bf_hi(bw.y)}, bb = {bf_lo(bw.z), bf_hi(bw.z), bf_lo(bw.w), bf_hi(bw.w)};
                const f32x4 ya = w0a * p2a + w1a * p1a + w2a * ea, yb = w0b * p2b + w1b * p1b + w2b * eb;
                *(u32x4*)(S0 + r * DM + 8 * cg) = pk8(ba * ya, bb * yb);
                p2a = p1a; p2b = p1b; p1a = ea; p1b = eb;
            }
        }
        pg8::MapPlain<DM> mp{(const char*)S1, (const char*)WCIN}; pg8::StaticOrder S; S.init(NTILE, 4, G, bx);
        build_row_scales(lds, S, SS);
        pg8::EpiConvB E{ws, conv_w, (const LAS float*)(lds + RVT_OFF)};
        pg8::gemm_phase<DM, pg8::EpiConvB, pg8::MapPlain<DM>>(lds + RING_OFF, mp, S, E);
    }
    SEAM(7);
    }
    REP(8) {
    if (IN(8)) {
        PH_TID(); KP(kp); unsigned char* ws = kp->ws; float* out = kp->out; bf16* S0 = (bf16*)(ws + WS_S0); bf16* S1 = (bf16*)(ws + WS_S1); bf16* WCOUT = (bf16*)(ws + WS_WCOUT); float* SS = (float*)(ws + WS_SS); float* XP = out + O_YP; float* XS = out + O_YS;
        pg8::MapHead<DM> mp{(const char*)S0, (const char*)WCOUT}; pg8::StaticOrder S; S.init(NTILE, DM / 256, G, bx);
        { BRowPlain br{WCOUT, DM, 2}; SEpiResid<1, 2> SE{nullptr, S1, SS + (size_t)MT * 16, nullptr}; sample_gemm<DM, 2, 8>(lds + RING_OFF, S0 + (size_t)MPR * DM, 32, vcu, G, br, SE, lane, wave); }
        pg8::EpiResid<1> E{nullptr, S1, SS, nullptr};
        pg8::gemm_phase<DM, pg8::EpiResid<1>, pg8::MapHead<DM>>(lds + RING_OFF, mp, S, E);
    }
    SEAM(8);
    }
    REP(9) {
    if (IN(9)) {
        PH_TID(); KP(kp); unsigned char* ws = kp->ws; bf16* S1 = (bf16*)(ws + WS_S1); bf16* W1 = (bf16*)(kp->out + O_YP); bf16* H = (bf16*)(ws + WS_H); float* SS = (float*)(ws + WS_SS);
        { BRowPlain br{W1, DM, 4}; SEpiUp SE{H, SS + (size_t)MT * 16}; sample_gemm<DM, 4, 4>(lds + RING_OFF, S1 + (size_t)MPR * DM, 64, vcu, G, br, SE, lane, wave); }
        pg8::MapHead<DM> mp{(const char*)S1, (const char*)W1}; pg8::StaticOrder S; S.init(NTILE, DFF / 256, G, bx);
        build_row_scales(lds, S, SS);
        pg8::EpiUp E{H, (const LAS float*)(lds + RVT_OFF), SS};
        pg8::gemm_phase<DM, pg8::EpiUp, pg8::MapHead<DM>>(lds + RING_OFF, mp, S, E);
    }
    SEAM(9);
    }
    if (IN(10)) {
        PH_TID(); KP(kp); unsigned char* ws = kp->ws; float* out = kp->out; bf16* S1 = (bf16*)(ws + WS_S1); bf16* W2 = (bf16*)(ws + WS_W2B); bf16* H = (bf16*)(ws + WS_H); float* XP = out + O_YP; float* XS = out + O_YS;
        pg8::MapHeadAT<DFF> mp{(const char*)H, (const char*)W2}; pg8::StaticOrder S; S.init(NTILE, DM / 256, G, bx);
        { BRowPlain br{W2, DFF, 2}; SEpiResid<2, 2> SE{nullptr, S1, nullptr, XS}; sample_gemm<DFF, 2, 8>(lds + RING_OFF, H + (size_t)MPR * DFF, 32, vcu, G, br, SE, lane, wave); }
        pg8::EpiResid<2> E{nullptr, S1, nullptr, XP};
        pg8::gemm_phase<DFF, pg8::EpiResid<2>, pg8::MapHeadAT<DFF>>(lds + RING_OFF, mp, S, E);
    }
#undef IN
#undef SEAM
#undef KP
#undef WSP
}

extern "C" void kernel_launch(void* const* d_in, const int* in_sizes, int n_in, void* d_out, int out_size, void* d_ws, size_t ws_size, hipStream_t stream) {
    static int grid = 0;
    if (grid == 0) {
        if (n_in != 21 || in_sizes[0] != MPR * DM || (size_t)out_size != O_END || ws_size < WS_END) {
            fprintf(stderr, "kernel_launch: unexpected problem: n_in %d in0 %d out %d ws %zu (need %zu); nothing launched\n", n_in, n_in > 0 ? in_sizes[0] : -1, out_size, ws_size, (size_t)WS_END); grid = -1; return; }
        int dev = 0, cus = 0, per_cu = 0;
        if (hipGetDevice(&dev) != hipSuccess || hipDeviceGetAttribute(&cus, hipDeviceAttributeMultiprocessorCount, dev) != hipSuccess) { fprintf(stderr, "kernel_launch: device query failed\n"); grid = -1; return; }
        if (hipFuncSetAttribute((const void*)trunk_fwd, hipFuncAttributeMaxDynamicSharedMemorySize, LDS_BYTES) != hipSuccess) { fprintf(stderr, "kernel_launch: hipFuncSetAttribute failed\n"); grid = -1; return; }
        if (hipOccupancyMaxActiveBlocksPerMultiprocessor(&per_cu, (const void*)trunk_fwd, 512, LDS_BYTES) != hipSuccess || per_cu < 1) {
            fprintf(stderr, "kernel_launch: occupancy query reports %d workgroups per CU; nothing launched\n", per_cu); (void)hipGetLastError(); grid = -1; return; }
        grid = cus;
    }
    if (grid < 0) return;
    if (hipMemsetAsync((char*)d_ws + WS_CTL, 0, CTL_ZERO_BYTES, stream) != hipSuccess) { fprintf(stderr, "kernel_launch: memset failed\n"); return; }
    Args a{};
    for (int i = 0; i < 21; ++i) a.in[i] = (const float*)d_in[i];
    a.out = (float*)d_out; a.ws = (unsigned char*)d_ws;
    for (int li = 0; li < N_LAUNCHES; ++li) {
        a.ph_lo = (N_LAUNCHES == 1) ? 0 : li; a.ph_hi = (N_LAUNCHES == 1) ? NPH : li + 1;
        hipLaunchKernelGGL(trunk_fwd, dim3(grid), dim3(512), LDS_BYTES, stream, a);
        const hipError_t le = hipPeekAtLastError();
        if (le != hipSuccess) { fprintf(stderr, "kernel_launch: launch %d failed: %s\n", li, hipGetErrorName(le)); break; }
    }
}
```

Baseline: 1.451 ms.

## Add 5-stage pipelined down-projection GEMM, blocked W2 layout, DPP conv taps, shared row-scale tables

```diff
diff --git a/kernel.hip b/kernel.hip
--- a/kernel.hip
+++ b/kernel.hip
@@ -207,6 +207,103 @@
 #undef PG8_SCHED
 }
 
+template <int K> struct MapR5 {
+    static constexpr int BMODE = 1;
+    const char* A; const char* Bt;
+    __device__ __forceinline__ void ptrs(const Unit& u, const char*& a, size_t& aH, const char*& b, size_t& bH) const {
+        a = A + (size_t)u.pm * 256 * K * 2; aH = (size_t)128 * 32 * 2;
+        b = Bt + (size_t)u.pn * 256 * K * 2; bH = (size_t)32 * 32 * 2; }
+};
+__host__ __device__ __forceinline__ int fswz(int r) { const int g = (r >> 2) & 3; return g == 0 ? 0 : (g == 1 ? 2 : (g == 2 ? 3 : 1)); }
+constexpr int NSTG = 5, STGB = 32768, RINGB = NSTG * STGB, SLICEB = 16384;
+template <int K, class Epi, class Map>
+__device__ __forceinline__ void gemm_phase_r5(LAS unsigned char* lds, const Map& MPp, const StaticOrder& S, const Epi& E) {
+    int tid = threadIdx.x; asm volatile("" : "+v"(tid));
+    const int wid = __builtin_amdgcn_readfirstlane(tid >> 6), lane = tid & 63, wr = wid >> 2, wc = wid & 3, fr = lane & 15, fq = lane >> 4;
+    constexpr int nt = K / 32;
+    const int R = wid * 16 + (lane >> 2), cs = (lane & 3) ^ fswz(lane >> 2);
+    const int Rb = (Map::BMODE == 1) ? (64 * (R >> 5) + perm32(R & 31)) : ((R & ~31) + perm32(R & 31));
+    const unsigned voffA = (unsigned)(R * 32 + 8 * cs) * 2u, voffB = (unsigned)(Rb * 32 + 8 * cs) * 2u;
+    const unsigned ldsw = (unsigned)wid * 1024u;
+    const int lrd = fr * 64 + ((fq ^ fswz(fr)) << 4);
+    const int aoff = (4 * wr) * 1024 + lrd, boff = 16384 + (2 * wc) * 1024 + lrd;
+#define PG8_GLDS(dstoff, gptr) __builtin_amdgcn_global_load_lds((const unsigned*)(gptr), (LAS unsigned*)(lds + (dstoff) + ldsw), 16, 0, 0)
+#define PG8_STAGE4(so_, pa, paH, pb, pbH) do { PG8_GLDS((so_), (pa) + voffA); PG8_GLDS((so_) + 8192, (pa) + (paH) + voffA); PG8_GLDS((so_) + 16384, (pb) + voffB); PG8_GLDS((so_) + 24576, (pb) + (pbH) + voffB); } while (0)
+#define PG8_WAIT_V(n) asm volatile("s_waitcnt vmcnt(" #n ")" ::: "memory")
+#define PG8_WAIT_L(n) asm volatile("s_waitcnt lgkmcnt(" #n ")" ::: "memory")
+#define PG8_BAR __builtin_amdgcn_s_barrier()
+#define PG8_SCHED __builtin_amdgcn_sched_barrier(0)
+    Unit cur, nxt; int ui = 0; cur.idx = 0;
+    if (!S.next(0, cur)) return;
+    f32x4 acc[2][2][4][2];
+#pragma unroll
+    for (int a = 0; a < 2; ++a)
+#pragma unroll
+        for (int b = 0; b < 2; ++b)
+#pragma unroll
+            for (int m = 0; m < 4; ++m)
+#pragma unroll
+                for (int n = 0; n < 2; ++n) acc[a][b][m][n] = (f32x4){0.f, 0.f, 0.f, 0.f};
+    const char* cA; const char* cB; size_t cAH, cBH;
+    MPp.ptrs(cur, cA, cAH, cB, cBH);
+#pragma unroll
+    for (int j = 0; j < 4; ++j) PG8_STAGE4(j * STGB, cA + (size_t)j * SLICEB, cAH, cB + (size_t)j * SLICEB, cBH);
+    if (wr == 1) PG8_BAR;
+    PG8_WAIT_V(12); PG8_BAR; PG8_BAR;
+    int so = 0, sprev = (NSTG - 1) * STGB;
+    for (;;) {
+        const bool has_next = S.next(ui + 1, nxt); nxt.idx = ui + 1;
+        const char* nA = cA; const char* nB = cB; size_t nAH = cAH, nBH = cBH;
+        if (has_next) MPp.ptrs(nxt, nA, nAH, nB, nBH);
+#pragma unroll 2
+        for (int t = 0; t < nt; ++t) {
+            bf16x8 At0[4], At1[4], B0f[2], B1f[2];
+#pragma unroll
+            for (int n = 0; n < 2; ++n) { B0f[n] = *(const LAS bf16x8*)(lds + so + boff + n * 1024); B1f[n] = *(const LAS bf16x8*)(lds + so + 8192 + boff + n * 1024); }
+            PG8_SCHED;
+#pragma unroll
+            for (int m = 0; m < 4; ++m) { At0[m] = *(const LAS bf16x8*)(lds + so + aoff + m * 1024); At1[m] = *(const LAS bf16x8*)(lds + so + 8192 + aoff + m * 1024); }
+            { const bool own = (t + 4 < nt); const int ts = own ? t + 4 : t + 4 - nt;
+              const char* sa = (own ? cA : nA) + (size_t)ts * SLICEB; const char* sb = (own ? cB : nB) + (size_t)ts * SLICEB;
+              PG8_STAGE4(sprev, sa, own ? cAH : nAH, sb, own ? cBH : nBH); }
+            PG8_WAIT_V(12); PG8_WAIT_L(0); PG8_BAR;
+            __builtin_amdgcn_s_setprio(1);
+#pragma unroll
+            for (int m = 0; m < 4; ++m)
+#pragma unroll
+                for (int n = 0; n < 2; ++n) {
+                    acc[0][0][m][n] = __builtin_amdgcn_mfma_f32_16x16x32_bf16(B0f[n], At0[m], acc[0][0][m][n], 0, 0, 0);
+                    acc[0][1][m][n] = __builtin_amdgcn_mfma_f32_16x16x32_bf16(B1f[n], At0[m], acc[0][1][m][n], 0, 0, 0);
+                    acc[1][0][m][n] = __builtin_amdgcn_mfma_f32_16x16x32_bf16(B0f[n], At1[m], acc[1][0][m][n], 0, 0, 0);
+                    acc[1][1][m][n] = __builtin_amdgcn_mfma_f32_16x16x32_bf16(B1f[n], At1[m], acc[1][1][m][n], 0, 0, 0); }
+            __builtin_amdgcn_s_setprio(0);
+            PG8_BAR; PG8_SCHED;
+            sprev = so; so += STGB; if (so == RINGB) so = 0;
+        }
+        if (wr == 0) PG8_BAR;
+        E(acc, cur, wr, wc, fr, fq);
+        if (!has_next) break;
+#pragma unroll
+        for (int a = 0; a < 2; ++a)
+#pragma unroll
+            for (int b = 0; b < 2; ++b)
+#pragma unroll
+                for (int m = 0; m < 4; ++m)
+#pragma unroll
+                    for (int n = 0; n < 2; ++n) acc[a][b][m][n] = (f32x4){0.f, 0.f, 0.f, 0.f};
+        cur = nxt; cA = nA; cB = nB; cAH = nAH; cBH = nBH; ++ui;
+        if (wr == 1) PG8_BAR;
+    }
+    PG8_WAIT_V(0);
+    PG8_BAR;
+#undef PG8_GLDS
+#undef PG8_STAGE4
+#undef PG8_WAIT_V
+#undef PG8_WAIT_L
+#undef PG8_BAR
+#undef PG8_SCHED
+}
+
 typedef const f32x4 (&AccRef)[2][2][4][2];
 struct EpiInProj {
     bf16* QKVU; const float* rinv0; const float* qn; const float* kn; float* out;
@@ -336,16 +433,16 @@
         for (int m = 0; m < 4; ++m) { float t = (s4[ai][m][0] + s4[ai][m][1]) + (s4[ai][m][2] + s4[ai][m][3]); t += __shfl_xor(t, 16); t += __shfl_xor(t, 32); rv[ai][m] = rsqrtf(t * (1.0f / 1024.0f) + EPS); }
 }
 struct EpiUp {
-    bf16* H; const LAS float* rvt; const float* SS;
+    bf16* H; const LAS float* rvt; const float* SS; int rsh;
     __device__ __forceinline__ void operator()(AccRef acc, const Unit& u, int wr, int wc, int fr, int fq) const {
         asm volatile("" : "+v"(fr), "+v"(fq));
         const int c0 = 256 * u.pn + 64 * wc + 8 * fq;
         float rvs[2][4];
-        if (u.idx < RVT_UNITS_) {
+        if ((u.idx >> rsh) < RVT_UNITS_) {
 #pragma unroll
             for (int ai = 0; ai < 2; ++ai)
 #pragma unroll
-                for (int m = 0; m < 4; ++m) rvs[ai][m] = rvt[u.idx * 256 + 128 * ai + 64 * wr + 16 * m + fr];
+                for (int m = 0; m < 4; ++m) rvs[ai][m] = rvt[(u.idx >> rsh) * 256 + 128 * ai + 64 * wr + 16 * m + fr];
         } else rows_rinv(SS, (size_t)256 * u.pm + 64 * wr + fr, fq, rvs);
 #pragma unroll
         for (int ai = 0; ai < 2; ++ai) {
@@ -365,15 +462,15 @@
     }
 };
 struct EpiConvE {
-    bf16* BE; const LAS float* rvt; const float* SS; float* out;
+    bf16* BE; const LAS float* rvt; const float* SS; float* out; int rsh;
     __device__ __forceinline__ void operator()(AccRef acc, const Unit& u, int wr, int wc, int fr, int fq) const {
         asm volatile("" : "+v"(fr), "+v"(fq));
         float rvs[2][4];
-        if (u.idx < RVT_UNITS_) {
+        if ((u.idx >> rsh) < RVT_UNITS_) {
 #pragma unroll
             for (int ai = 0; ai < 2; ++ai)
 #pragma unroll
-                for (int m = 0; m < 4; ++m) rvs[ai][m] = rvt[u.idx * 256 + 128 * ai + 64 * wr + 16 * m + fr];
+                for (int m = 0; m < 4; ++m) rvs[ai][m] = rvt[(u.idx >> rsh) * 256 + 128 * ai + 64 * wr + 16 * m + fr];
         } else rows_rinv(SS, (size_t)256 * u.pm + 64 * wr + fr, fq, rvs);
         const int ch0 = 128 * u.pn + 32 * wc + 8 * fq;
 #pragma unroll
@@ -392,39 +489,44 @@
     }
 };
 struct EpiConvB {
-    unsigned char* ws; const float* cw; const LAS float* rvt;
+    unsigned char* ws; const float* cw; const LAS float* rvt; int tsh;
     __device__ __forceinline__ void operator()(AccRef acc, const Unit& u, int wr, int wc, int fr, int fq) const {
         asm volatile("" : "+v"(fr), "+v"(fq));
         const bf16* BE = (const bf16*)(ws + WS_H_OFF); bf16* S0 = (bf16*)(ws + WS_S0_OFF);
-        const LAS float* rvp = rvt + (u.idx < RVT_UNITS_ ? u.idx : 0) * 256 + 64 * wr + fr;
+        const int tslot = u.idx << tsh; const LAS float* rvp = rvt + (tslot < RVT_UNITS_ ? tslot : 0) * 256 + 64 * wr + fr;
         const unsigned rb = 256u * (unsigned)u.pm + 64u * (unsigned)wr + (unsigned)fr;
 #pragma unroll
         for (int bj = 0; bj < 2; ++bj) {
             const int ch0 = 256 * u.pn + 128 * bj + 32 * wc + 8 * fq;
             const u32x4 W0 = pk8(*(const f32x4*)(cw + ch0), *(const f32x4*)(cw + ch0 + 4)), W1 = pk8(*(const f32x4*)(cw + DM + ch0), *(const f32x4*)(cw + DM + ch0 + 4)),
                         W2 = pk8(*(const f32x4*)(cw + 2 * DM + ch0), *(const f32x4*)(cw + 2 * DM + ch0 + 4));
-            u32x4 ec[3], en[3];
 #define ECB_OFF(r_) ((((r_) >> 8) * (unsigned)(256 * 2048) + (unsigned)((1024 + ch0) >> 5) * 8192u + ((r_) & 255u) * 32u + (unsigned)(ch0 & 31)) * 2u)
-#define ECB_LD(e_, k_) { const unsigned r_ = rb + 128u * ((k_) >> 2) + 16u * ((k_) & 3); const unsigned pos_ = r_ & (unsigned)(SEQ - 1); \
-                e_[0] = *(const u32x4*)((const char*)BE + ECB_OFF(r_)); \
-                { const unsigned r1_ = pos_ >= 1u ? r_ - 1u : r_; e_[1] = *(const u32x4*)((const char*)BE + ECB_OFF(r1_)); } \
-                { const unsigned r2_ = pos_ >= 2u ? r_ - 2u : r_; e_[2] = *(const u32x4*)((const char*)BE + ECB_OFF(r2_)); } }
-            ECB_LD(ec, 0)
+#define ECB_LDX(k_) (*(const u32x4*)((const char*)BE + ECB_OFF(rb + 128u * ((k_) >> 2) + 16u * ((k_) & 3))))
+#define ECB_LDH(ai_) (*(const u32x4*)((const char*)BE + ECB_OFF((rb - (unsigned)fr + 128u * (ai_) >= 16u ? rb + 128u * (ai_) - 16u : rb + 128u * (ai_)))))
+#define ECB_S1(p_, x_) (unsigned)__builtin_amdgcn_update_dpp(__builtin_amdgcn_mov_dpp((int)(p_), 0x121, 0xf, 0xf, false), (int)(x_), 0x111, 0xf, 0xf, false)
+#define ECB_S2(p_, x_) (unsigned)__builtin_amdgcn_update_dpp(__builtin_amdgcn_mov_dpp((int)(p_), 0x122, 0xf, 0xf, false), (int)(x_), 0x112, 0xf, 0xf, false)
+            u32x4 xc = ECB_LDX(0), xn = xc, pv = ECB_LDH(0), h4 = ECB_LDH(1);
 #pragma unroll
             for (int k = 0; k < 8; ++k) {
-                if (k + 1 < 8) ECB_LD(en, k + 1)
+                if (k + 1 < 8) xn = ECB_LDX(k + 1);
+                if (k == 4) pv = h4;
                 const int ai = k >> 2, m = k & 3; const unsigned r = rb + 128u * ai + 16u * m; const unsigned pos = r & (unsigned)(SEQ - 1);
+                u32x4 x1, x2;
+                x1.x = ECB_S1(pv.x, xc.x); x1.y = ECB_S1(pv.y, xc.y); x1.z = ECB_S1(pv.z, xc.z); x1.w = ECB_S1(pv.w, xc.w);
+                x2.x = ECB_S2(pv.x, xc.x); x2.y = ECB_S2(pv.y, xc.y); x2.z = ECB_S2(pv.z, xc.z); x2.w = ECB_S2(pv.w, xc.w);
                 const f32x4 z4 = {0.f, 0.f, 0.f, 0.f};
-                const f32x4 e0a = bf4_lo(ec[0]), e0b = bf4_hi(ec[0]);
-                const f32x4 e1a = pos >= 1u ? bf4_lo(ec[1]) : z4, e1b = pos >= 1u ? bf4_hi(ec[1]) : z4;
-                const f32x4 e2a = pos >= 2u ? bf4_lo(ec[2]) : z4, e2b = pos >= 2u ? bf4_hi(ec[2]) : z4;
+                const f32x4 e0a = bf4_lo(xc), e0b = bf4_hi(xc);
+                const f32x4 e1a = pos >= 1u ? bf4_lo(x1) : z4, e1b = pos >= 1u ? bf4_hi(x1) : z4;
+                const f32x4 e2a = pos >= 2u ? bf4_lo(x2) : z4, e2b = pos >= 2u ? bf4_hi(x2) : z4;
                 const f32x4 ya = bf4_lo(W0) * e2a + bf4_lo(W1) * e1a + bf4_lo(W2) * e0a, yb = bf4_hi(W0) * e2b + bf4_hi(W1) * e1b + bf4_hi(W2) * e0b;
-                const float rv = (u.idx < RVT_UNITS_) ? rvp[128 * ai + 16 * m] : row_rinv((const float*)(ws + WS_SS_OFF), (size_t)r, fq);
+                const float rv = (tslot < RVT_UNITS_) ? rvp[128 * ai + 16 * m] : row_rinv((const float*)(ws + WS_SS_OFF), (size_t)r, fq);
                 *(u32x4*)((char*)S0 + (r * (unsigned)DM + (unsigned)ch0) * 2u) = pk8((acc[ai][bj][m][0] * rv) * ya, (acc[ai][bj][m][1] * rv) * yb);
-#pragma unroll
-                for (int q = 0; q < 3; ++q) ec[q] = en[q];
+                pv = xc; xc = xn;
             }
-#undef ECB_LD
+#undef ECB_LDX
+#undef ECB_LDH
+#undef ECB_S1
+#undef ECB_S2
 #undef ECB_OFF
         }
     }
@@ -443,7 +545,7 @@
         const bf16* ap = As + (size_t)row * K + kq * KQ + 8 * fq;
         const bf16* bp[NF];
 #pragma unroll
-        for (int nf = 0; nf < NF; ++nf) bp[nf] = brow(item, nf) + (size_t)fr * K + kq * KQ + 8 * fq;
+        for (int nf = 0; nf < NF; ++nf) bp[nf] = brow.base(item, nf, fr, kq * KQ, fq);
         f32x4 acc[NF];
 #pragma unroll
         for (int nf = 0; nf < NF; ++nf) acc[nf] = (f32x4){0.f, 0.f, 0.f, 0.f};
@@ -453,7 +555,7 @@
         for (int ks = 0; ks < KQ / 32; ++ks) {
             const bf16x8 a = *(const bf16x8*)(ap + 32 * ks);
 #pragma unroll
-            for (int nf = 0; nf < NF; ++nf) { const bf16x8 b = *(const bf16x8*)(bp[nf] + 32 * ks); acc[nf] = __builtin_amdgcn_mfma_f32_16x16x32_bf16(b, a, acc[nf], 0, 0, 0); }
+            for (int nf = 0; nf < NF; ++nf) { const bf16x8 b = *(const bf16x8*)(bp[nf] + brow.step(ks)); acc[nf] = __builtin_amdgcn_mfma_f32_16x16x32_bf16(b, a, acc[nf], 0, 0, 0); }
         }
         LAS f32x4* red = (LAS f32x4*)lds;
         if (kq > 0) {
@@ -470,8 +572,15 @@
         __syncthreads();
     }
 }
-struct BRowPlain { const bf16* Bt; int K, NF; __device__ __forceinline__ const bf16* operator()(int item, int nf) const { return Bt + (size_t)(item * NF + nf) * 16 * K; } };
-struct BRowConvIn { const bf16* Bt; __device__ __forceinline__ const bf16* operator()(int item, int nf) const { return Bt + (size_t)(1024 * nf + 16 * item) * DM; } };
+struct BRowPlain { const bf16* Bt; int K, NF;
+    __device__ __forceinline__ const bf16* base(int item, int nf, int fr, int k0, int fq) const { return Bt + (size_t)((item * NF + nf) * 16 + fr) * K + k0 + 8 * fq; }
+    __device__ __forceinline__ int step(int ks) const { return 32 * ks; } };
+struct BRowB32 { const bf16* Bt; int K, NF;
+    __device__ __forceinline__ const bf16* base(int item, int nf, int fr, int k0, int fq) const { const int n = (item * NF + nf) * 16 + fr; return Bt + (size_t)(n >> 8) * 256 * K + (size_t)(k0 >> 5) * 8192 + (size_t)(n & 255) * 32 + 8 * fq; }
+    __device__ __forceinline__ int step(int ks) const { return ks * 8192; } };
+struct BRowConvIn { const bf16* Bt;
+    __device__ __forceinline__ const bf16* base(int item, int nf, int fr, int k0, int fq) const { return Bt + (size_t)(1024 * nf + 16 * item + fr) * DM + k0 + 8 * fq; }
+    __device__ __forceinline__ int step(int ks) const { return 32 * ks; } };
 struct SEpiInProj {
     bf16* QKVU; const float* rinv0; const float* qn; const float* kn; float* out;
     struct Pre { float rv; };
@@ -622,43 +731,47 @@
 constexpr int RING_OFF = 0, RING_BYTES = 131072;
 constexpr int LDSCTL_OFF = RING_BYTES, MISC_OFF = LDSCTL_OFF + 320;
 constexpr int RVT_OFF = LDSCTL_OFF + 512, RVT_UNITS = pg8::RVT_UNITS_;
-constexpr int LDS_BYTES = 147456;
+constexpr int LDS_BYTES = 163840;
 constexpr int AT_KL = 0, AT_VL = 24576, AT_BIAS = 49152, AT_WSF = 57344, AT_OST = 59392;
 constexpr int PL_D = 0, PL_W = 32768;
 
-__device__ __forceinline__ void build_row_scales(LAS unsigned char* lds, const pg8::StaticOrder& S, const float* SS) {
+__device__ __forceinline__ void build_row_scales(LAS unsigned char* lds, const pg8::StaticOrder& S, const float* SS, const int rsh = 0) {
     int tid = threadIdx.x; asm volatile("" : "+v"(tid));
     LAS float* tab = (LAS float*)(lds + RVT_OFF);
     const int half = tid >> 8, t = tid & 255;
     for (int i0 = 0; i0 < RVT_UNITS; i0 += 4) {
         f32x4 p[2][4]; bool ok[2];
 #pragma unroll
-        for (int j = 0; j < 2; ++j) { pg8::Unit u; ok[j] = S.next(i0 + 2 * j + half, u); const size_t r = ok[j] ? (size_t)256 * u.pm + t : 0;
+        for (int j = 0; j < 2; ++j) { pg8::Unit u; ok[j] = S.next((i0 + 2 * j + half) << rsh, u); const size_t r = ok[j] ? (size_t)256 * u.pm + t : 0;
 #pragma unroll
             for (int q = 0; q < 4; ++q) p[j][q] = *(const f32x4*)(SS + r * 16 + 4 * q); }
 #pragma unroll
         for (int j = 0; j < 2; ++j) if (ok[j]) { const f32x4 a = (p[j][0] + p[j][1]) + (p[j][2] + p[j][3]); tab[(i0 + 2 * j + half) * 256 + t] = rsqrtf(((a[0] + a[1]) + (a[2] + a[3])) * (1.0f / 1024.0f) + EPS); }
-        pg8::Unit u2; if (!S.next(i0 + 4, u2)) break;
+        pg8::Unit u2; if (!S.next((i0 + 4) << rsh, u2)) break;
     }
     __syncthreads();
 }
 
-template <bool GAIN>
+template <bool GAIN, bool B32 = false, bool NGAIN = false>
 __device__ __forceinline__ void transpose_item(const float* W, int K, int N, bf16* WT, const float* gain, LAS float* scr, int item, int lane) {
-    const int nblk = N / 32, kb = item / nblk, nb = item % nblk, k0 = 64 * kb, n0 = 32 * nb;
-    float wv[32];
-    const float* wp = W + (size_t)(k0 + (lane >> 5)) * N + n0 + (lane & 31);
-#pragma unroll
-    for (int i = 0; i < 32; ++i) wv[i] = wp[(size_t)(2 * i) * N];
+    const int nblk = N / 64, kb = item / nblk, nb = item % nblk, k0 = 64 * kb, n0 = 64 * nb;
+    float wv[64];
+    const float* wp = W + (size_t)k0 * N + n0 + lane;
+#pragma unroll
+    for (int i = 0; i < 64; ++i) wv[i] = wp[(size_t)i * N];
     float gl = 1.f; if (GAIN) gl = gain[k0 + lane];
-#pragma unroll
-    for (int i = 0; i < 32; ++i) { const int kk = 2 * i + (lane >> 5); const float gk = GAIN ? __shfl(gl, kk) : 1.f; scr[kk * 33 + (lane & 31)] = wv[i] * gk; }
+    float gn = 1.f; if (NGAIN) gn = gain[n0 + lane];
+#pragma unroll
+    for (int i = 0; i < 64; ++i) { const float gk = GAIN ? __shfl(gl, i) : (NGAIN ? gn : 1.f); scr[i * 64 + (lane ^ i)] = wv[i] * gk; }
     LDS_WAIT(); asm volatile("" ::: "memory");
     const int c = lane & 7;
 #pragma unroll
-    for (int j = 0; j < 4; ++j) { const int n = (lane >> 3) + 8 * j; const LAS float* s = scr + (8 * c) * 33 + n;
-        u32x4 o; o.x = pk2(s[0 * 33], s[1 * 33]); o.y = pk2(s[2 * 33], s[3 * 33]); o.z = pk2(s[4 * 33], s[5 * 33]); o.w = pk2(s[6 * 33], s[7 * 33]);
-        *(u32x4*)(WT + (size_t)(n0 + n) * K + k0 + 8 * c) = o; }
+    for (int j = 0; j < 8; ++j) { const int n = (lane >> 3) + 8 * j;
+#define TI_S(q_) scr[(8 * c + (q_)) * 64 + (n ^ (8 * c + (q_)))]
+        u32x4 o; o.x = pk2(TI_S(0), TI_S(1)); o.y = pk2(TI_S(2), TI_S(3)); o.z = pk2(TI_S(4), TI_S(5)); o.w = pk2(TI_S(6), TI_S(7));
+#undef TI_S
+        if (B32) { const int kk = k0 + 8 * c, nn = n0 + n; *(u32x4*)(WT + (size_t)(nn >> 8) * 256 * K + (size_t)(kk >> 5) * 8192 + (size_t)(nn & 255) * 32 + (kk & 31)) = o; }
+        else *(u32x4*)(WT + (size_t)(n0 + n) * K + k0 + 8 * c) = o; }
     LDS_WAIT(); asm volatile("" ::: "memory");
 }
 
@@ -850,17 +963,20 @@
     bf16x8 af[4];
 #pragma unroll
     for (int ks = 0; ks < 4; ++ks) af[ks] = *(const LAS bf16x8*)(dt + fr * 256 + ((((4 * ks + fq) ^ fr) & 15) << 4));
-    const float* scp = pool_scale + 128 * g + 4 * fq;
     bf16* orow = MIX + (row0 + fr) * DM + 512 + 128 * g + 4 * fq;
 #pragma unroll
-    for (int nf = 0; nf < 8; ++nf) {
-        f32x4 acc = {0.f, 0.f, 0.f, 0.f};
-#pragma unroll
-        for (int ks = 0; ks < 4; ++ks) acc = __builtin_amdgcn_mfma_f32_16x16x32_bf16(wf[nf][ks], af[ks], acc, 0, 0, 0);
-        const f32x4 sc = *(const f32x4*)(scp + 16 * nf);
-        acc = acc * sc;
-        u32x2 w; w.x = pk2(acc[0], acc[1]); w.y = pk2(acc[2], acc[3]);
-        *(u32x2*)(orow + 16 * nf) = w;
+    for (int nf = 0; nf < 8; nf += 2) {
+        u32x2 wp[2];
+#pragma unroll
+        for (int h = 0; h < 2; ++h) {
+            f32x4 acc = {0.f, 0.f, 0.f, 0.f};
+#pragma unroll
+            for (int ks = 0; ks < 4; ++ks) acc = __builtin_amdgcn_mfma_f32_16x16x32_bf16(wf[nf + h][ks], af[ks], acc, 0, 0, 0);
+            wp[h].x = pk2(acc[0], acc[1]); wp[h].y = pk2(acc[2], acc[3]);
+        }
+        const auto rx = __builtin_amdgcn_permlane16_swap(wp[0].x, wp[1].x, false, false), ry = __builtin_amdgcn_permlane16_swap(wp[0].y, wp[1].y, false, false);
+        u32x4 w4; w4.x = rx[0]; w4.y = ry[0]; w4.z = rx[1]; w4.w = ry[1];
+        *(u32x4*)(orow - 4 * fq + 16 * (nf + (fq & 1)) + 8 * (fq >> 1)) = w4;
     }
     LDS_WAIT(); __builtin_amdgcn_wave_barrier();
 }
@@ -903,17 +1019,20 @@
     bf16x8 af[4];
 #pragma unroll
     for (int ks = 0; ks < 4; ++ks) af[ks] = *(const LAS bf16x8*)(dt + fr * 256 + ((((4 * ks + fq) ^ fr) & 15) << 4));
-    const float* scp = pool_scale + 128 * g + 4 * fq;
     bf16* orow = MIX + (row0 + fr) * DM + 512 + 128 * g + 4 * fq;
 #pragma unroll
-    for (int nf = 0; nf < 8; ++nf) {
-        f32x4 acc = {0.f, 0.f, 0.f, 0.f};
-#pragma unroll
-        for (int ks = 0; ks < 4; ++ks) acc = __builtin_amdgcn_mfma_f32_16x16x32_bf16(wf[nf][ks], af[ks], acc, 0, 0, 0);
-        const f32x4 sc = *(const f32x4*)(scp + 16 * nf);
-        acc = acc * sc;
-        u32x2 w; w.x = pk2(acc[0], acc[1]); w.y = pk2(acc[2], acc[3]);
-        *(u32x2*)(orow + 16 * nf) = w;
+    for (int nf = 0; nf < 8; nf += 2) {
+        u32x2 wp[2];
+#pragma unroll
+        for (int h = 0; h < 2; ++h) {
+            f32x4 acc = {0.f, 0.f, 0.f, 0.f};
+#pragma unroll
+            for (int ks = 0; ks < 4; ++ks) acc = __builtin_amdgcn_mfma_f32_16x16x32_bf16(wf[nf + h][ks], af[ks], acc, 0, 0, 0);
+            wp[h].x = pk2(acc[0], acc[1]); wp[h].y = pk2(acc[2], acc[3]);
+        }
+        const auto rx = __builtin_amdgcn_permlane16_swap(wp[0].x, wp[1].x, false, false), ry = __builtin_amdgcn_permlane16_swap(wp[0].y, wp[1].y, false, false);
+        u32x4 w4; w4.x = rx[0]; w4.y = ry[0]; w4.z = rx[1]; w4.w = ry[1];
+        *(u32x4*)(orow - 4 * fq + 16 * (nf + (fq & 1)) + 8 * (fq >> 1)) = w4;
     }
     LDS_WAIT(); __builtin_amdgcn_wave_barrier();
 }
@@ -982,17 +1101,17 @@
         float* RINV0 = (float*)(ws + WS_RINV0); bf16* POOLW = (bf16*)(ws + WS_POOLW); bf16* WIN = (bf16*)(ws + WS_WIN); bf16* WOUT = (bf16*)(ws + WS_WOUT); bf16* W1 = (bf16*)(ws + WS_W1); bf16* W2 = (bf16*)(ws + WS_W2);
         bf16* WCIN = (bf16*)(ws + WS_WCIN); bf16* WCOUT = (bf16*)(ws + WS_WCOUT); bf16* S1 = (bf16*)(ws + WS_S1);
         LAS float* scr = (LAS float*)(lds + RING_OFF + wave * 16384);
-        constexpr int I_IN = 16 * 40, I_OUT = 16 * 32, I_W1 = 16 * 128, I_W2 = 64 * 32, I_CIN = 16 * 96, I_COUT = 16 * 32, I_PW = 4 * 8;
+        constexpr int I_IN = 16 * 20, I_OUT = 16 * 16, I_W1 = 16 * 64, I_W2 = 64 * 16, I_CIN = 16 * 48, I_COUT = 16 * 16, I_PW = 4 * 4;
         constexpr int NITEMS = I_IN + I_OUT + I_W1 + I_W2 + I_CIN + I_COUT + I_PW;
         for (int it = gw; it < NITEMS; it += NGW) {
             int r = it;
             if (r < I_IN) { transpose_item<true>(ev_w_in, DM, EVIN, WIN, norm_mix, scr, r, lane); continue; } r -= I_IN;
             if (r < I_OUT) { transpose_item<false>(ev_w_out, DM, DM, WOUT, nullptr, scr, r, lane); continue; } r -= I_OUT;
             if (r < I_W1) { transpose_item<true>(ffn_w1, DM, DFF, W1, norm_ffn, scr, r, lane); continue; } r -= I_W1;
-            if (r < I_W2) { transpose_item<false>(ffn_w2, DFF, DM, W2, nullptr, scr, r, lane); continue; } r -= I_W2;
+            if (r < I_W2) { transpose_item<false, true>(ffn_w2, DFF, DM, W2, nullptr, scr, r, lane); continue; } r -= I_W2;
             if (r < I_CIN) { transpose_item<true>(conv_w_in, DM, CIN, WCIN, norm_mix + DM, scr, r, lane); continue; } r -= I_CIN;
             if (r < I_COUT) { transpose_item<false>(conv_w_out, DM, DM, WCOUT, nullptr, scr, r, lane); continue; } r -= I_COUT;
-            { const int g = r >> 3; transpose_item<false>(pool_w + (size_t)g * 16384, 128, 128, POOLW + (size_t)g * 16384, nullptr, scr, r & 7, lane); }
+            { const int g = r >> 2; transpose_item<false, false, true>(pool_w + (size_t)g * 16384, 128, 128, POOLW + (size_t)g * 16384, kp->in[17] + 128 * g, scr, r & 3, lane); }
         }
         for (int m = gw * 4; m < MT; m += NGW * 4) {
             const float* xr = (m < MPR) ? x_prompt + (size_t)m * DM : x_sample + (size_t)(m - MPR) * DM;
@@ -1035,10 +1154,10 @@
               const float* norm_ffn = kp->in[7]; const float* ffn_w1 = kp->in[8]; const float* ffn_w2 = kp->in[9];
               bf16* W1B = (bf16*)(out + O_YP); bf16* W2B = (bf16*)(ws + WS_W2B);
               LAS float* scr = (LAS float*)(lds + RING_OFF + wave * 16384);
-              constexpr int I_W1 = 16 * 128, I_W2 = 64 * 32;
+              constexpr int I_W1 = 16 * 64, I_W2 = 64 * 16;
               for (int it = ((rem == 0) ? bx : bx - rem) * 8 + wave; it < I_W1 + I_W2; it += nlate * 8) {
                   if (it < I_W1) transpose_item<true>(ffn_w1 + (size_t)DM * DFF, DM, DFF, W1B, norm_ffn + DM, scr, it, lane);
-                  else transpose_item<false>(ffn_w2 + (size_t)DFF * DM, DFF, DM, W2B, nullptr, scr, it - I_W1, lane); } } }
+                  else transpose_item<false, true>(ffn_w2 + (size_t)DFF * DM, DFF, DM, W2B, nullptr, scr, it - I_W1, lane); } } }
     }
     SEAM(1);
     }
@@ -1085,8 +1204,9 @@
         PH_TID(); KP(kp); unsigned char* ws = kp->ws; bf16* S1 = (bf16*)(ws + WS_S1); bf16* W1 = (bf16*)(ws + WS_W1); bf16* H = (bf16*)(ws + WS_H); float* SS = (float*)(ws + WS_SS);
         { BRowPlain br{W1, DM, 4}; SEpiUp SE{H, SS + (size_t)MT * 16}; sample_gemm<DM, 4, 4>(lds + RING_OFF, S1 + (size_t)MPR * DM, 64, vcu, G, br, SE, lane, wave); }
         pg8::MapHead<DM> mp{(const char*)S1, (const char*)W1}; pg8::StaticOrder S; S.init(NTILE, DFF / 256, G, bx);
-        build_row_scales(lds, S, SS);
-        pg8::EpiUp E{H, (const LAS float*)(lds + RVT_OFF), SS};
+        const int rsh = (G == 256) ? 2 : 0;
+        build_row_scales(lds, S, SS, rsh);
+        pg8::EpiUp E{H, (const LAS float*)(lds + RVT_OFF), SS, rsh};
         pg8::gemm_phase<DM, pg8::EpiUp, pg8::MapHead<DM>>(lds + RING_OFF, mp, S, E);
     }
     SEAM(4);
@@ -1094,10 +1214,12 @@
     REP(5) {
     if (IN(5)) {
         PH_TID(); KP(kp); unsigned char* ws = kp->ws; float* out = kp->out; bf16* S1 = (bf16*)(ws + WS_S1); bf16* W2 = (bf16*)(ws + WS_W2); bf16* H = (bf16*)(ws + WS_H); float* SS = (float*)(ws + WS_SS); float* XP = out + O_YP; float* XS = out + O_YS;
-        pg8::MapHeadAT<DFF> mp{(const char*)H, (const char*)W2}; pg8::StaticOrder S; S.init(NTILE, DM / 256, G, bx);
-        { BRowPlain br{W2, DFF, 2}; SEpiResid<1, 2> SE{nullptr, S1, SS + (size_t)MT * 16, nullptr}; sample_gemm<DFF, 2, 8>(lds + RING_OFF, H + (size_t)MPR * DFF, 32, vcu, G, br, SE, lane, wave); }
+        pg8::MapR5<DFF> mp{(const char*)H, (const char*)W2}; pg8::StaticOrder S; S.init(NTILE, DM / 256, G, bx);
+        { BRowB32 br{W2, DFF, 2}; SEpiResid<1, 2> SE{nullptr, S1, SS + (size_t)MT * 16, nullptr}; sample_gemm<DFF, 2, 8>(lds + RING_OFF, H + (size_t)MPR * DFF, 32, vcu, G, br, SE, lane, wave); }
         pg8::EpiResid<1> E{nullptr, S1, SS, nullptr};
-        pg8::gemm_phase<DFF, pg8::EpiResid<1>, pg8::MapHeadAT<DFF>>(lds + RING_OFF, mp, S, E);
+        { const unsigned st0 = MISC[8], st1 = MISC[9];
+          pg8::gemm_phase_r5<DFF, pg8::EpiResid<1>, pg8::MapR5<DFF>>(lds + RING_OFF, mp, S, E);
+          if (tid == 0) { MISC[8] = st0; MISC[9] = st1; } __syncthreads(); }
     }
     SEAM(5);
     }
@@ -1106,8 +1228,9 @@
         PH_TID(); KP(kp); unsigned char* ws = kp->ws; float* out = kp->out; bf16* S1 = (bf16*)(ws + WS_S1); bf16* WCIN = (bf16*)(ws + WS_WCIN); bf16* BE = (bf16*)(ws + WS_H); float* SS = (float*)(ws + WS_SS);
         pg8::MapConvE<DM> mp{(const char*)S1, (const char*)WCIN}; pg8::StaticOrder S; S.init(NTILE, 8, G, bx);
         { BRowConvIn br{WCIN}; SEpiConvIn SE{BE, SS + (size_t)MT * 16, out}; sample_gemm<DM, 3, 4>(lds + RING_OFF, S1 + (size_t)MPR * DM, 64, vcu, G, br, SE, lane, wave); }
-        build_row_scales(lds, S, SS);
-        pg8::EpiConvE E{BE, (const LAS float*)(lds + RVT_OFF), SS, out};
+        const int rsh = (G == 256) ? 1 : 0;
+        build_row_scales(lds, S, SS, rsh);
+        pg8::EpiConvE E{BE, (const LAS float*)(lds + RVT_OFF), SS, out, rsh};
         pg8::gemm_phase<DM, pg8::EpiConvE, pg8::MapConvE<DM>>(lds + RING_OFF, mp, S, E);
     }
     SEAM(6);
@@ -1140,8 +1263,12 @@
             }
         }
         pg8::MapPlain<DM> mp{(const char*)S1, (const char*)WCIN}; pg8::StaticOrder S; S.init(NTILE, 4, G, bx);
-        build_row_scales(lds, S, SS);
-        pg8::EpiConvB E{ws, conv_w, (const LAS float*)(lds + RVT_OFF)};
+        int tsh = 1;
+        { pg8::StaticOrder S6; S6.init(NTILE, 8, G, bx);
+          for (int i = 0; i < 6 && tsh; ++i) { pg8::Unit a6, a7; const bool h7 = S.next(i, a7), h6 = S6.next(2 * i, a6); if (h7 && (!h6 || a6.pm != a7.pm)) tsh = 0; if (!h7) break; } }
+        if (!tsh) build_row_scales(lds, S, SS);
+        else if (G == 256) tsh = 0;
+        pg8::EpiConvB E{ws, conv_w, (const LAS float*)(lds + RVT_OFF), tsh};
         pg8::gemm_phase<DM, pg8::EpiConvB, pg8::MapPlain<DM>>(lds + RING_OFF, mp, S, E);
     }
     SEAM(7);
@@ -1161,18 +1288,19 @@
         PH_TID(); KP(kp); unsigned char* ws = kp->ws; bf16* S1 = (bf16*)(ws + WS_S1); bf16* W1 = (bf16*)(kp->out + O_YP); bf16* H = (bf16*)(ws + WS_H); float* SS = (float*)(ws + WS_SS);
         { BRowPlain br{W1, DM, 4}; SEpiUp SE{H, SS + (size_t)MT * 16}; sample_gemm<DM, 4, 4>(lds + RING_OFF, S1 + (size_t)MPR * DM, 64, vcu, G, br, SE, lane, wave); }
         pg8::MapHead<DM> mp{(const char*)S1, (const char*)W1}; pg8::StaticOrder S; S.init(NTILE, DFF / 256, G, bx);
-        build_row_scales(lds, S, SS);
-        pg8::EpiUp E{H, (const LAS float*)(lds + RVT_OFF), SS};
+        const int rsh = (G == 256) ? 2 : 0;
+        build_row_scales(lds, S, SS, rsh);
+        pg8::EpiUp E{H, (const LAS float*)(lds + RVT_OFF), SS, rsh};
         pg8::gemm_phase<DM, pg8::EpiUp, pg8::MapHead<DM>>(lds + RING_OFF, mp, S, E);
     }
     SEAM(9);
     }
     if (IN(10)) {
         PH_TID(); KP(kp); unsigned char* ws = kp->ws; float* out = kp->out; bf16* S1 = (bf16*)(ws + WS_S1); bf16* W2 = (bf16*)(ws + WS_W2B); bf16* H = (bf16*)(ws + WS_H); float* XP = out + O_YP; float* XS = out + O_YS;
-        pg8::MapHeadAT<DFF> mp{(const char*)H, (const char*)W2}; pg8::StaticOrder S; S.init(NTILE, DM / 256, G, bx);
-        { BRowPlain br{W2, DFF, 2}; SEpiResid<2, 2> SE{nullptr, S1, nullptr, XS}; sample_gemm<DFF, 2, 8>(lds + RING_OFF, H + (size_t)MPR * DFF, 32, vcu, G, br, SE, lane, wave); }
+        pg8::MapR5<DFF> mp{(const char*)H, (const char*)W2}; pg8::StaticOrder S; S.init(NTILE, DM / 256, G, bx);
+        { BRowB32 br{W2, DFF, 2}; SEpiResid<2, 2> SE{nullptr, S1, nullptr, XS}; sample_gemm<DFF, 2, 8>(lds + RING_OFF, H + (size_t)MPR * DFF, 32, vcu, G, br, SE, lane, wave); }
         pg8::EpiResid<2> E{nullptr, S1, nullptr, XP};
-        pg8::gemm_phase<DFF, pg8::EpiResid<2>, pg8::MapHeadAT<DFF>>(lds + RING_OFF, mp, S, E);
+        pg8::gemm_phase_r5<DFF, pg8::EpiResid<2>, pg8::MapR5<DFF>>(lds + RING_OFF, mp, S, E);
     }
 #undef IN
 #undef SEAM
```

Result: no change. 1.444 ms (-0.4%).
